# Performance work log

Hardware: AMD Instinct MI355X
Metric: run time of the kernel (lower is better)

## Reference

```python
"""One inference step of a hybrid decoder layer: parallel mLSTM + Mamba-2 SSD head groups (Hymba-style),
each branch carrying its own SiLU gate path, with Gemma-3n-style per-layer input embeddings.

Inputs:
  x_prompt (BATCH, SEQ, D_MODEL), x_sample (DEC_BATCH, DEC_SEQ, D_MODEL)
  p_prompt (DEPTH, BATCH, SEQ, PLE_DIM), p_sample (DEPTH, DEC_BATCH, DEC_SEQ, PLE_DIM)
  state_m_C    (DEPTH, DEC_BATCH, M_HEADS, M_QK_DIM, M_V_DIM)    mLSTM stabilised matrix memory
  state_m_n    (DEPTH, DEC_BATCH, M_HEADS, M_QK_DIM)             mLSTM stabilised normaliser
  state_m_m    (DEPTH, DEC_BATCH, M_HEADS)                       mLSTM running-max stabiliser
  state_m_conv (DEPTH, DEC_BATCH, CONV_K-1, D_M)                 mLSTM q/k short-conv buffer (raw inputs)
  state_s_ssm  (DEPTH, DEC_BATCH, S_HEADS, S_HEAD_DIM, S_STATE)  SSD recurrent state
  state_s_conv (DEPTH, DEC_BATCH, CONV_K-1, CONV_DIM)            SSD x/B/C short-conv buffer (raw inputs)
  followed by the shared weights.
Output tuple:
  (y_prompt (BATCH, SEQ, D_MODEL), y_sample (DEC_BATCH, DEC_SEQ, D_MODEL),
   prompt new states  m_C, m_n, m_m, m_conv, s_ssm, s_conv  (leading DEPTH, BATCH),
   sample new states  m_C, m_n, m_m, m_conv, s_ssm, s_conv  (leading DEPTH, DEC_BATCH))
  each in the layout of the corresponding state_* input.
"""
import math
import jax, jax.numpy as jnp
from jax import lax
import numpy as np

D_MODEL = 4096
BATCH = 4
SEQ = 2048
DEPTH = 1
DEC_BATCH = 128
DEC_SEQ = 4

D_MIX = 2 * D_MODEL
D_M = D_MIX // 2
D_S = D_MIX - D_M
M_HEADS = 8
M_HEAD_IN = D_M // M_HEADS
M_V_DIM = D_M // M_HEADS
M_QK_DIM = M_V_DIM // 2
S_HEAD_DIM = 64
S_HEADS = D_S // S_HEAD_DIM
S_STATE = 128
S_GROUPS = 8
S_HPG = S_HEADS // S_GROUPS
CONV_DIM = D_S + 2 * S_GROUPS * S_STATE
CONV_K = 4
CHUNK = 64
PLE_DIM = 256
GATE_CAP = 15.0
EPS = 1e-6
IN_SIZES = (D_M, D_M, D_M, D_M, M_HEADS, M_HEADS, D_S, CONV_DIM, S_HEADS)
IN_COLS = 4 * D_M + 2 * M_HEADS + D_S + CONV_DIM + S_HEADS


def _rmsnorm(x, g):
    xf = x.astype(jnp.float32)
    y = xf * lax.rsqrt(jnp.mean(xf * xf, axis=-1, keepdims=True) + EPS)
    return (y * g.astype(jnp.float32)).astype(x.dtype)


def _softcap(x):
    return GATE_CAP * jnp.tanh(x / GATE_CAP)


def _causal_conv(u, buf, w, b):
    L = u.shape[1]
    full = jnp.concatenate([buf.astype(u.dtype), u], axis=1)
    y = b
    for j in range(CONV_K):
        y = y + full[:, j:j + L] * w[j]
    return y, full[:, full.shape[1] - (CONV_K - 1):]


def _to_chunks(t, nc, c):
    return jnp.moveaxis(t.reshape(t.shape[0], nc, c, *t.shape[2:]), 1, 0)


def _mlstm(q, k, v, ig, lf, C0, n0, m0):
    bsz, L = q.shape[:2]
    c = math.gcd(L, CHUNK)
    nc = L // c
    causal = jnp.tril(jnp.ones((c, c), dtype=bool))

    def step(carry, inp):
        C, n, m = carry
        qc, kc, vc, igc, lfc = inp
        b = jnp.cumsum(lfc, axis=1)
        dmat = jnp.where(causal[None, :, :, None],
                         b[:, :, None, :] - b[:, None, :, :] + igc[:, None, :, :], -jnp.inf)
        inter = b + m[:, None, :]
        m_t = jnp.maximum(inter, jnp.max(dmat, axis=2))
        w = jnp.exp(dmat - m_t[:, :, None, :])
        a_inter = jnp.exp(inter - m_t)
        s = jnp.einsum('bthd,bshd->btsh', qc, kc) * w
        num = jnp.einsum('btsh,bshv->bthv', s, vc) + a_inter[..., None] * jnp.einsum('bthd,bhdv->bthv', qc, C)
        den = jnp.sum(s, axis=2) + a_inter * jnp.einsum('bthd,bhd->bth', qc, n)
        h = num / jnp.maximum(jnp.abs(den), jnp.exp(-m_t))[..., None]
        b_end = b[:, -1]
        lw = b_end[:, None, :] - b + igc
        m_new = jnp.maximum(b_end + m, jnp.max(lw, axis=1))
        wk = jnp.exp(lw - m_new[:, None, :])
        decay = jnp.exp(b_end + m - m_new)
        C_new = decay[..., None, None] * C + jnp.einsum('bsh,bshd,bshv->bhdv', wk, kc, vc)
        n_new = decay[..., None] * n + jnp.einsum('bsh,bshd->bhd', wk, kc)
        return (C_new, n_new, m_new), h

    f32 = jnp.float32
    xs = tuple(_to_chunks(t.astype(f32), nc, c) for t in (q, k, v, ig, lf))
    (C, n, m), h = lax.scan(step, (C0.astype(f32), n0.astype(f32), m0.astype(f32)), xs)
    return jnp.moveaxis(h, 0, 1).reshape(bsz, L, M_HEADS, M_V_DIM), C, n, m


def _ssd(x, dt, la, bm, cm, h0):
    bsz, L = x.shape[:2]
    c = math.gcd(L, CHUNK)
    nc = L // c
    causal = jnp.tril(jnp.ones((c, c), dtype=bool))

    def step(h, inp):
        xc, dtc, lac, bc, cc = inp
        a = jnp.cumsum(lac, axis=1)
        decay = jnp.exp(jnp.where(causal[None, :, :, None, None], a[:, :, None] - a[:, None], -jnp.inf))
        xdt = xc * dtc[..., None]
        cb = jnp.einsum('btgn,bsgn->btsg', cc, bc)
        y = (jnp.einsum('btsg,btsgr,bsgrp->btgrp', cb, decay, xdt)
             + jnp.exp(a)[..., None] * jnp.einsum('btgn,bgrpn->btgrp', cc, h))
        a_end = a[:, -1]
        h_new = (jnp.exp(a_end)[..., None, None] * h
                 + jnp.einsum('bsgr,bsgrp,bsgn->bgrpn', jnp.exp(a_end[:, None] - a), xdt, bc))
        return h_new, y

    f32 = jnp.float32
    xs = tuple(_to_chunks(t.astype(f32), nc, c) for t in (x, dt, la, bm, cm))
    h, y = lax.scan(step, h0.astype(f32), xs)
    return jnp.moveaxis(y, 0, 1).reshape(bsz, L, S_GROUPS, S_HPG, S_HEAD_DIM), h


def _layer(x, p, m_conv0, m_C0, m_n0, m_m0, s_conv0, s_h0, w):
    (norm_in, w_in, b_ig, b_fg, m_conv_w, m_conv_b, w_q, w_k, m_norm,
     s_conv_w, s_conv_b, dt_bias, a_log, d_skip, s_norm, w_out, ple_proj, ple_gate, ple_norm) = w
    bsz, L, _ = x.shape
    f32 = jnp.float32
    xn = _rmsnorm(x, norm_in)
    proj = xn @ w_in
    u_m, v_m, o_m, z_m, ig, fg, z_s, xbc, dt = jnp.split(proj, np.cumsum(IN_SIZES)[:-1].tolist(), axis=-1)

    uc, m_conv1 = _causal_conv(u_m, m_conv0, m_conv_w, m_conv_b)
    uc = jax.nn.silu(uc).reshape(bsz, L, M_HEADS, M_HEAD_IN)
    q = jnp.einsum('blhe,hed->blhd', uc, w_q)
    k = jnp.einsum('blhe,hed->blhd', uc, w_k) * (M_QK_DIM ** -0.5)
    v = v_m.reshape(bsz, L, M_HEADS, M_V_DIM)
    ig = _softcap(ig.astype(f32) + b_ig)
    lf = jax.nn.log_sigmoid(_softcap(fg.astype(f32) + b_fg))
    hm, m_C1, m_n1, m_m1 = _mlstm(q, k, v, ig, lf, m_C0, m_n0, m_m0)
    hm = jax.nn.sigmoid(o_m.astype(f32)).reshape(bsz, L, M_HEADS, M_V_DIM) * hm
    hm = _rmsnorm(hm, m_norm.reshape(M_HEADS, M_V_DIM)).reshape(bsz, L, D_M).astype(x.dtype)
    hm = hm * jax.nn.silu(z_m)

    xc, s_conv1 = _causal_conv(xbc, s_conv0, s_conv_w, s_conv_b)
    xc = jax.nn.silu(xc)
    xs, bm, cm = jnp.split(xc, [D_S, D_S + S_GROUPS * S_STATE], axis=-1)
    xs = xs.reshape(bsz, L, S_GROUPS, S_HPG, S_HEAD_DIM).astype(f32)
    bm = bm.reshape(bsz, L, S_GROUPS, S_STATE)
    cm = cm.reshape(bsz, L, S_GROUPS, S_STATE)
    dt = jax.nn.softplus(dt.astype(f32) + dt_bias).reshape(bsz, L, S_GROUPS, S_HPG)
    a = -jnp.exp(a_log.astype(f32)).reshape(S_GROUPS, S_HPG)
    ys, s_h1 = _ssd(xs, dt, dt * a, bm, cm, s_h0.reshape(bsz, S_GROUPS, S_HPG, S_HEAD_DIM, S_STATE))
    ys = ys + d_skip.astype(f32).reshape(S_GROUPS, S_HPG, 1) * xs
    ys = ys.reshape(bsz, L, D_S).astype(x.dtype) * jax.nn.silu(z_s)
    ys = _rmsnorm(ys.reshape(bsz, L, S_GROUPS, D_S // S_GROUPS),
                  s_norm.reshape(S_GROUPS, D_S // S_GROUPS)).reshape(bsz, L, D_S)

    x = x + jnp.concatenate([hm, ys], axis=-1) @ w_out
    gate = jax.nn.sigmoid(_rmsnorm(x, ple_norm) @ ple_gate)
    x = x + gate * (p.astype(x.dtype) @ ple_proj)
    return x, (m_C1, m_n1, m_m1, m_conv1, s_h1.reshape(bsz, S_HEADS, S_HEAD_DIM, S_STATE), s_conv1)


def setup_inputs(seed: int = 0) -> dict:
    key = jax.random.key(seed)
    ks = jax.random.split(key, 32)
    nrm = jax.random.normal
    f32 = jnp.float32
    dt0 = jnp.exp(jax.random.uniform(ks[20], (DEPTH, S_HEADS), f32, math.log(1e-3), math.log(1e-1)))
    return {
        "x_prompt": nrm(ks[0], (BATCH, SEQ, D_MODEL), f32),
        "x_sample": nrm(ks[1], (DEC_BATCH, DEC_SEQ, D_MODEL), f32),
        "p_prompt": nrm(ks[2], (DEPTH, BATCH, SEQ, PLE_DIM), f32),
        "p_sample": nrm(ks[3], (DEPTH, DEC_BATCH, DEC_SEQ, PLE_DIM), f32),
        "state_m_C": 0.05 * nrm(ks[4], (DEPTH, DEC_BATCH, M_HEADS, M_QK_DIM, M_V_DIM), f32),
        "state_m_n": 0.05 * nrm(ks[5], (DEPTH, DEC_BATCH, M_HEADS, M_QK_DIM), f32),
        "state_m_m": nrm(ks[6], (DEPTH, DEC_BATCH, M_HEADS), f32),
        "state_m_conv": nrm(ks[7], (DEPTH, DEC_BATCH, CONV_K - 1, D_M), f32),
        "state_s_ssm": 0.1 * nrm(ks[8], (DEPTH, DEC_BATCH, S_HEADS, S_HEAD_DIM, S_STATE), f32),
        "state_s_conv": nrm(ks[9], (DEPTH, DEC_BATCH, CONV_K - 1, CONV_DIM), f32),
        "norm_in": 1.0 + 0.02 * nrm(ks[10], (DEPTH, D_MODEL), f32),
        "w_in": nrm(ks[11], (DEPTH, D_MODEL, IN_COLS), f32) * D_MODEL ** -0.5,
        "b_ig": -1.0 + 0.5 * nrm(ks[12], (DEPTH, M_HEADS), f32),
        "b_fg": 3.0 + 0.5 * nrm(ks[13], (DEPTH, M_HEADS), f32),
        "m_conv_w": 0.5 * nrm(ks[14], (DEPTH, CONV_K, D_M), f32),
        "m_conv_b": 0.02 * nrm(ks[15], (DEPTH, D_M), f32),
        "w_q": nrm(ks[16], (DEPTH, M_HEADS, M_HEAD_IN, M_QK_DIM), f32) * M_HEAD_IN ** -0.5,
        "w_k": nrm(ks[17], (DEPTH, M_HEADS, M_HEAD_IN, M_QK_DIM), f32) * M_HEAD_IN ** -0.5,
        "m_norm": 1.0 + 0.02 * nrm(ks[18], (DEPTH, D_M), f32),
        "s_conv_w": 0.5 * nrm(ks[19], (DEPTH, CONV_K, CONV_DIM), f32),
        "s_conv_b": 0.02 * nrm(ks[21], (DEPTH, CONV_DIM), f32),
        "dt_bias": dt0 + jnp.log(-jnp.expm1(-dt0)),
        "a_log": jnp.log(jax.random.uniform(ks[22], (DEPTH, S_HEADS), f32, 1.0, 16.0)),
        "d_skip": 1.0 + 0.1 * nrm(ks[23], (DEPTH, S_HEADS), f32),
        "s_norm": 1.0 + 0.02 * nrm(ks[24], (DEPTH, D_S), f32),
        "w_out": nrm(ks[25], (DEPTH, D_MIX, D_MODEL), f32) * D_MIX ** -0.5,
        "ple_proj": nrm(ks[26], (DEPTH, PLE_DIM, D_MODEL), f32) * PLE_DIM ** -0.5,
        "ple_gate": nrm(ks[27], (DEPTH, D_MODEL, D_MODEL), f32) * D_MODEL ** -0.5,
        "ple_norm": 1.0 + 0.02 * nrm(ks[28], (DEPTH, D_MODEL), f32),
        "final_norm": 1.0 + 0.02 * nrm(ks[29], (D_MODEL,), f32),
    }


def reference(x_prompt, x_sample, p_prompt, p_sample, state_m_C, state_m_n, state_m_m, state_m_conv,
              state_s_ssm, state_s_conv, norm_in, w_in, b_ig, b_fg, m_conv_w, m_conv_b, w_q, w_k, m_norm,
              s_conv_w, s_conv_b, dt_bias, a_log, d_skip, s_norm, w_out, ple_proj, ple_gate, ple_norm,
              final_norm):
    f32 = jnp.float32
    bp = x_prompt.shape[0]
    yp, ysm = x_prompt, x_sample
    new_p = [[] for _ in range(6)]
    new_s = [[] for _ in range(6)]
    for i in range(DEPTH):
        w = (norm_in[i], w_in[i], b_ig[i], b_fg[i], m_conv_w[i], m_conv_b[i], w_q[i], w_k[i], m_norm[i],
             s_conv_w[i], s_conv_b[i], dt_bias[i], a_log[i], d_skip[i], s_norm[i], w_out[i],
             ple_proj[i], ple_gate[i], ple_norm[i])
        yp, sp = _layer(yp, p_prompt[i],
                        jnp.zeros((bp, CONV_K - 1, D_M), x_prompt.dtype),
                        jnp.zeros((bp, M_HEADS, M_QK_DIM, M_V_DIM), f32),
                        jnp.zeros((bp, M_HEADS, M_QK_DIM), f32),
                        jnp.full((bp, M_HEADS), -jnp.inf, f32),
                        jnp.zeros((bp, CONV_K - 1, CONV_DIM), x_prompt.dtype),
                        jnp.zeros((bp, S_HEADS, S_HEAD_DIM, S_STATE), f32), w)
        ysm, ss = _layer(ysm, p_sample[i], state_m_conv[i], state_m_C[i], state_m_n[i], state_m_m[i],
                         state_s_conv[i], state_s_ssm[i], w)
        for lst, st in zip(new_p, sp):
            lst.append(st)
        for lst, st in zip(new_s, ss):
            lst.append(st)
    y_prompt = _rmsnorm(yp, final_norm)
    y_sample = _rmsnorm(ysm, final_norm)
    p_C, p_n, p_m, p_mconv, p_ssm, p_sconv = (jnp.stack(l) for l in new_p)
    s_C, s_n, s_m, s_mconv, s_ssm, s_sconv = (jnp.stack(l) for l in new_s)
    return (y_prompt, y_sample, p_C, p_n, p_m, p_mconv, p_ssm, p_sconv, s_C, s_n, s_m, s_mconv, s_ssm, s_sconv)
```

## Files before the change

kernel.hip:

```cpp
#include <hip/hip_runtime.h>
#include <cstdio>

#ifndef PROBE_DUP
#define PROBE_DUP -1
#endif
#ifndef MK_N_LAUNCHES
#define MK_N_LAUNCHES 1
#endif

#define GAS __attribute__((address_space(1)))
#define LAS __attribute__((address_space(3)))
typedef unsigned short bf16;
typedef unsigned v4u __attribute__((ext_vector_type(4)));
typedef unsigned v2u __attribute__((ext_vector_type(2)));
typedef float f32x4 __attribute__((ext_vector_type(4)));
typedef float f32x2 __attribute__((ext_vector_type(2)));
typedef short bf16x8 __attribute__((ext_vector_type(8)));

constexpr int NWAVES = 8, NTHREADS = 512;
constexpr int MTOK = 8704, MPR = 8192, DM = 4096, SEQ = 2048;
constexpr int NPROJ = 26624, NW1 = 26880, INCOLS = 26704;
constexpr float EPS = 1e-6f;
enum { I_XP = 0, I_XS, I_PP, I_PS, I_MC, I_MN, I_MM, I_MCONV, I_SSSM, I_SCONV, I_NORMIN, I_WIN, I_BIG, I_BFG, I_MCW, I_MCB, I_WQ, I_WK, I_MNORM,
       I_SCW, I_SCB, I_DTB, I_ALOG, I_DSKIP, I_SNORM, I_WOUT, I_PLEPROJ, I_PLEGATE, I_PLENORM, I_FNORM, N_IN };
constexpr size_t O_Y = 0, O_PC = 35651584, O_PN = 39845888, O_PM = 39854080, O_PMCONV = 39854112, O_PSSM = 39903264, O_PSCONV = 42000416,
                 O_SC = 42074144, O_SN = 176291872, O_SM = 176554016, O_SMCONV = 176555040, O_SSSM = 178127904, O_SSCONV = 245236768, O_END = 247596064;
constexpr size_t MiB = 1u << 20;
constexpr size_t WS_CTL = 0, CTL_ZERO_BYTES = 4 * MiB;
constexpr size_t WS_NRM = 1 * MiB, WS_RS1 = 2 * MiB, WS_RS2 = 2 * MiB + 65536;
constexpr size_t WS_W1T = 4 * MiB, WS_W2T = 214 * MiB, WS_WGT = 278 * MiB, WS_WPT = 310 * MiB, WS_WQK = 312 * MiB, WS_XN = 316 * MiB, WS_PB = 384 * MiB,
                 WS_PROJ = 389 * MiB, WS_GATES = 831 * MiB, WS_UC = 840 * MiB, WS_QK = 908 * MiB, WS_XBC = 976 * MiB, WS_MG = 1078 * MiB, WS_SG = 1080 * MiB,
                 WS_MIX = 1085 * MiB, WS_X1 = 1221 * MiB, WS_X1G = 1357 * MiB, WS_PPB = 1425 * MiB,
                 WS_KWT = 1493 * MiB, WS_XWT = 1525 * MiB, WS_BMT = 1589 * MiB, WS_KWS = 1605 * MiB, WS_NALL = 1606 * MiB, WS_DENI = 1607 * MiB, WS_CS = 1608 * MiB, WS_MPD = 1609 * MiB, WS_END = 1610 * MiB;
constexpr size_t WS_NUMI = WS_UC, WS_INTER = WS_XN, WS_YI = WS_W1T, WS_YS = WS_W1T + 64 * MiB, WS_VT = WS_W1T + 128 * MiB;
constexpr int CW_TMO = 0, CW_BAR = 4096;
constexpr int LDSCTL_OFF = 131072, LDS_BYTES = 147456;

__device__ __forceinline__ unsigned f2bf(float f) { unsigned u = __builtin_bit_cast(unsigned, f); return (u + 0x7fffu + ((u >> 16) & 1u)) >> 16; }
typedef __bf16 bf16x2_t __attribute__((ext_vector_type(2)));
__device__ __forceinline__ unsigned pk2(float lo, float hi) { const f32x2 v = {lo, hi}; return __builtin_bit_cast(unsigned, __builtin_convertvector(v, bf16x2_t)); }
__device__ __forceinline__ float bflo(unsigned w) { return __builtin_bit_cast(float, w << 16); }
__device__ __forceinline__ float bfhi(unsigned w) { return __builtin_bit_cast(float, w & 0xffff0000u); }
__device__ __forceinline__ float bf2f(bf16 b) { return __builtin_bit_cast(float, (unsigned)b << 16); }
__device__ __forceinline__ float sigm(float x) { return 1.f / (1.f + __expf(-x)); }
__device__ __forceinline__ float silu(float x) { return x / (1.f + __expf(-x)); }
__device__ __forceinline__ float softplus(float x) { return fmaxf(x, 0.f) + log1pf(__expf(-fabsf(x))); }
__device__ __forceinline__ float softcap(float x) { return 15.f * tanhf(x * (1.f / 15.f)); }
__device__ __forceinline__ float wave_sum(float v) {
#pragma unroll
    for (int o = 1; o < 64; o <<= 1) v += __shfl_xor(v, o);
    return v;
}
#define LDS_WAIT() asm volatile("s_waitcnt lgkmcnt(0)" ::: "memory")

namespace pg8 {
constexpr int BM = 256, BK = 64, HALF = 128, HTB = HALF * BK * 2, STAGE_BYTES = 8 * HTB, NXCD = 8, WGM = 8;
__host__ __device__ __forceinline__ int lds_byte(int r, int c) { const int st = (r >> 4) * 2 + (c >> 5), rr = r & 15, cc = c & 31, ob = rr * 64 + cc * 2; return st * 1024 + (ob ^ (((ob >> 9) & 1) << 5)); }
__host__ __device__ __forceinline__ void stage_rc(int b, int& R, int& C) { const int st = b / 1024, sb = b % 1024, swz = sb ^ (((sb >> 9) & 1) << 5); R = (st >> 1) * 16 + swz / 64; C = (st & 1) * 32 + (swz % 64) / 2; }
__host__ __device__ __forceinline__ int perm32(int rho) { const int n = rho >> 4, i = rho & 15; return 8 * (i >> 2) + 4 * n + (i & 3); }
struct Unit { int pm, pn; };
struct Gemm { const bf16* A; const bf16* Bt; int lda, ldb, K; };
struct Order {
    int nM, nN, nwg, G, c, kshift, kmul, rep;
    __device__ void init(int nM_, int nN_, int G_, int c_, int kshift_ = 0, int kmul_ = 0, int rep_ = 1) { nM = nM_; nN = nN_; nwg = nM * nN; G = G_; c = c_; kshift = kshift_; kmul = kmul_; rep = rep_; }
    __device__ bool next(int i, Unit& u) const {
        const int L = i * G + c; if (L >= nwg * rep) return false;
        int wgid = (rep == 1) ? L : (L % nwg); { const int q = nwg / NXCD, r = nwg % NXCD, xcd = wgid % NXCD, off = wgid / NXCD; wgid = (xcd < r ? xcd * (q + 1) : r * (q + 1) + (xcd - r) * q) + off; }
        const int nig = WGM * nN, gid = wgid / nig, fm = gid * WGM, gsz = (nM - fm) < WGM ? (nM - fm) : WGM;
        u.pm = fm + ((wgid % nig) % gsz); u.pn = (wgid % nig) / gsz; return true;
    }
    __device__ __forceinline__ int a_koff(const Unit& u) const { return (u.pn >> kshift) * kmul; }
    __device__ __forceinline__ void a_ready(const Unit&) const {}
    __device__ __forceinline__ void done(const Unit&) const {}
};

template <class Epi, class Sched, bool ALIGN_EPI = true>
__device__ __forceinline__ void gemm_phase(LAS unsigned char* lds, const Gemm g, const Sched& S, const Epi& E) {
    const int tid = threadIdx.x, wid = __builtin_amdgcn_readfirstlane(tid >> 6), lane = tid & 63, wr = wid >> 2, wc = wid & 3, fr = lane & 15, fq = lane >> 4;
    const int K = g.K, nt = K / BK;
    unsigned voffA[2], voffB[2];
#pragma unroll
    for (int i = 0; i < 2; ++i) { int R, C; stage_rc(tid * 16 + i * 8192, R, C); const int Rb = Epi::PERM ? ((R & ~31) + perm32(R & 31)) : R;
        voffA[i] = (unsigned)(R * g.lda + C) * 2u; voffB[i] = (unsigned)(Rb * g.ldb + C) * 2u; }
    const size_t kstep = (size_t)(BK * 2);
    const size_t hstepA = (size_t)HALF * g.lda * 2, hstepB = (size_t)HALF * g.ldb * 2;
    const size_t tstepA = 2 * hstepA, tstepB = 2 * hstepB;
    const unsigned ldsw = (unsigned)wid * 1024u;
    const int aoff = lds_byte(wr * 64 + fr, fq * 8), boff = lds_byte(wc * 32 + fr, fq * 8);
#define PG8_SA(b, h) (((b) * 2 + (h)) * HTB)
#define PG8_SB(b, h) ((4 + (b) * 2 + (h)) * HTB)
#define PG8_STAGE(bufoff, gbase, voff) do { _Pragma("unroll") for (int _i = 0; _i < 2; ++_i) \
        __builtin_amdgcn_global_load_lds((const unsigned*)((const char*)(gbase) + (voff)[_i]), (LAS unsigned*)(lds + (bufoff) + ldsw + _i * 8192), 16, 0, 0); } while (0)
#define PG8_LDA(dst, b, h) do { _Pragma("unroll") for (int m = 0; m < 4; ++m) _Pragma("unroll") for (int k = 0; k < 2; ++k) dst[m][k] = *(const LAS bf16x8*)(lds + PG8_SA(b, h) + aoff + m * 2048 + k * 1024); } while (0)
#define PG8_LDB(dst, b, h) do { _Pragma("unroll") for (int n = 0; n < 2; ++n) _Pragma("unroll") for (int k = 0; k < 2; ++k) dst[n][k] = *(const LAS bf16x8*)(lds + PG8_SB(b, h) + boff + n * 2048 + k * 1024); } while (0)
#define PG8_MMA(ai, bj, At, Bt) do { __builtin_amdgcn_s_setprio(1); _Pragma("unroll") for (int m = 0; m < 4; ++m) _Pragma("unroll") for (int n = 0; n < 2; ++n) _Pragma("unroll") for (int k = 0; k < 2; ++k) \
        acc[ai][bj][m][n] = __builtin_amdgcn_mfma_f32_16x16x32_bf16(Bt[n][k], At[m][k], acc[ai][bj][m][n], 0, 0, 0); __builtin_amdgcn_s_setprio(0); } while (0)
#define PG8_WAIT_V(n) asm volatile("s_waitcnt vmcnt(" #n ")" ::: "memory")
#define PG8_WAIT_L(n) asm volatile("s_waitcnt lgkmcnt(" #n ")" ::: "memory")
#define PG8_BAR __builtin_amdgcn_s_barrier()
#define PG8_SCHED __builtin_amdgcn_sched_barrier(0)
    Unit cur, nxt; int ui = 0;
    if (!S.next(0, cur)) return;
    f32x4 acc[2][2][4][2];
#pragma unroll
    for (int a = 0; a < 2; ++a)
#pragma unroll
        for (int b = 0; b < 2; ++b)
#pragma unroll
            for (int m = 0; m < 4; ++m)
#pragma unroll
                for (int n = 0; n < 2; ++n) acc[a][b][m][n] = (f32x4){0.f, 0.f, 0.f, 0.f};
    bf16x8 At[4][2], B0[2][2], B1[2][2];
    const char* cA = (const char*)g.A + (size_t)cur.pm * tstepA + (size_t)S.a_koff(cur) * 2; const char* cB = (const char*)g.Bt + (size_t)cur.pn * tstepB;
    S.a_ready(cur);
    PG8_STAGE(PG8_SB(0, 0), cB, voffB); PG8_STAGE(PG8_SB(0, 1), cB + hstepB, voffB); PG8_STAGE(PG8_SA(0, 0), cA, voffA); PG8_STAGE(PG8_SA(0, 1), cA + hstepA, voffA);
    if (wr == 1) PG8_BAR;
    PG8_WAIT_V(2); PG8_BAR;
    PG8_STAGE(PG8_SB(1, 0), cB + kstep, voffB); PG8_STAGE(PG8_SA(1, 0), cA + kstep, voffA); PG8_STAGE(PG8_SB(1, 1), cB + hstepB + kstep, voffB);
    PG8_WAIT_V(6); PG8_BAR;
    for (;;) {
        const bool has_next = S.next(ui + 1, nxt);
        const char* nA = has_next ? (const char*)g.A + (size_t)nxt.pm * tstepA + (size_t)S.a_koff(nxt) * 2 : cA; const char* nB = has_next ? (const char*)g.Bt + (size_t)nxt.pn * tstepB : cB;
        for (int t = 0; t < nt; t += 2) {
            const bool last = (t == nt - 2);
            const char* a1 = cA + (size_t)(t + 1) * kstep;
            const char* a2 = last ? nA : cA + (size_t)(t + 2) * kstep; const char* b2 = last ? nB : cB + (size_t)(t + 2) * kstep;
            const char* a3 = a2 + kstep; const char* b3 = b2 + kstep;
            if (last && has_next) S.a_ready(nxt);
            PG8_LDB(B0, 0, 0); PG8_LDB(B1, 0, 1); PG8_SCHED; PG8_LDA(At, 0, 0); PG8_STAGE(PG8_SA(1, 1), a1 + hstepA, voffA);
            PG8_WAIT_V(8); PG8_WAIT_L(0); PG8_BAR; PG8_MMA(0, 0, At, B0); PG8_MMA(0, 1, At, B1); PG8_BAR; PG8_SCHED;
            PG8_LDA(At, 0, 1); PG8_STAGE(PG8_SB(0, 0), b2, voffB); PG8_STAGE(PG8_SB(0, 1), b2 + hstepB, voffB); PG8_STAGE(PG8_SA(0, 0), a2, voffA);
            PG8_WAIT_V(8); PG8_WAIT_L(0); PG8_BAR; PG8_MMA(1, 0, At, B0); PG8_MMA(1, 1, At, B1); PG8_BAR; PG8_SCHED;
            PG8_LDB(B0, 1, 0); PG8_LDB(B1, 1, 1); PG8_SCHED; PG8_LDA(At, 1, 0); PG8_STAGE(PG8_SA(0, 1), a2 + hstepA, voffA);
            PG8_WAIT_V(8); PG8_WAIT_L(0); PG8_BAR; PG8_MMA(0, 0, At, B0); PG8_MMA(0, 1, At, B1); PG8_BAR; PG8_SCHED;
            PG8_LDA(At, 1, 1); PG8_STAGE(PG8_SB(1, 0), b3, voffB); PG8_STAGE(PG8_SB(1, 1), b3 + hstepB, voffB); PG8_STAGE(PG8_SA(1, 0), a3, voffA);
            PG8_WAIT_V(8); PG8_WAIT_L(0); PG8_BAR; PG8_MMA(1, 0, At, B0); PG8_MMA(1, 1, At, B1); PG8_BAR; PG8_SCHED;
        }
        if constexpr (ALIGN_EPI) { if (wr == 0) PG8_BAR; }
        E(acc, cur, wr, wc, fr, fq); S.done(cur);
        if (!has_next) break;
#pragma unroll
        for (int a = 0; a < 2; ++a)
#pragma unroll
            for (int b = 0; b < 2; ++b)
#pragma unroll
                for (int m = 0; m < 4; ++m)
#pragma unroll
                    for (int n = 0; n < 2; ++n) acc[a][b][m][n] = (f32x4){0.f, 0.f, 0.f, 0.f};
        cur = nxt; cA = nA; cB = nB; ++ui;
        if constexpr (ALIGN_EPI) { if (wr == 1) PG8_BAR; }
    }
    PG8_WAIT_V(0);
    if constexpr (!ALIGN_EPI) { if (wr == 0) PG8_BAR; }
    PG8_BAR;
#undef PG8_SA
#undef PG8_SB
#undef PG8_STAGE
#undef PG8_LDA
#undef PG8_LDB
#undef PG8_MMA
#undef PG8_WAIT_V
#undef PG8_WAIT_L
#undef PG8_BAR
#undef PG8_SCHED
}

struct EpiBf16 {
    static constexpr bool PERM = true;
    bf16* O; int ldc;
    __device__ __forceinline__ void operator()(const f32x4 (&acc)[2][2][4][2], const Unit& u, int wr, int wc, int fr, int fq) const {
        const int row0 = u.pm * BM + wr * 64 + fr, col0 = u.pn * BM + wc * 32 + 8 * fq;
#pragma unroll
        for (int ai = 0; ai < 2; ++ai)
#pragma unroll
            for (int m = 0; m < 4; ++m) { bf16* rowp = O + (size_t)(row0 + ai * HALF + m * 16) * ldc + col0;
#pragma unroll
                for (int bj = 0; bj < 2; ++bj) { const f32x4 v0 = acc[ai][bj][m][0], v1 = acc[ai][bj][m][1];
                    v4u w; w.x = pk2(v0[0], v0[1]); w.y = pk2(v0[2], v0[3]); w.z = pk2(v1[0], v1[1]); w.w = pk2(v1[2], v1[3]);
                    *(v4u*)(rowp + bj * HALF) = w; } }
    }
};
struct EpiProj {
    static constexpr bool PERM = true;
    bf16* O; float* Gt;
    __device__ __forceinline__ void operator()(const f32x4 (&acc)[2][2][4][2], const Unit& u, int wr, int wc, int fr, int fq) const {
        const int row0 = u.pm * BM + wr * 64 + fr;
        if (u.pn < 104) {
            const int col0 = u.pn * BM + wc * 32 + 8 * fq;
#pragma unroll
            for (int ai = 0; ai < 2; ++ai)
#pragma unroll
                for (int m = 0; m < 4; ++m) { bf16* rowp = O + (size_t)(row0 + ai * HALF + m * 16) * NPROJ + col0;
#pragma unroll
                    for (int bj = 0; bj < 2; ++bj) { const f32x4 v0 = acc[ai][bj][m][0], v1 = acc[ai][bj][m][1];
                        v4u w; w.x = pk2(v0[0], v0[1]); w.y = pk2(v0[2], v0[3]); w.z = pk2(v1[0], v1[1]); w.w = pk2(v1[2], v1[3]);
                        *(v4u*)(rowp + bj * HALF) = w; } }
        } else {
            const int col0 = wc * 32 + 8 * fq;
#pragma unroll
            for (int ai = 0; ai < 2; ++ai)
#pragma unroll
                for (int m = 0; m < 4; ++m) { float* rowp = Gt + (size_t)(row0 + ai * HALF + m * 16) * 256 + col0;
#pragma unroll
                    for (int bj = 0; bj < 2; ++bj)
#pragma unroll
                        for (int n = 0; n < 2; ++n) *(f32x4*)(rowp + bj * HALF + 4 * n) = acc[ai][bj][m][n]; }
        }
    }
};
struct EpiX1 {
    static constexpr bool PERM = false;
    const float* xp; const float* xs; const float* gn; float* X1; bf16* X1G; float* RS; float ssw;
    __device__ __forceinline__ void operator()(const f32x4 (&acc)[2][2][4][2], const Unit& u, int wr, int wc, int fr, int fq) const {
        const int row0 = u.pm * BM + wr * 64 + fr, col0 = u.pn * BM + wc * 32 + 4 * fq;
#pragma unroll
        for (int ai = 0; ai < 2; ++ai)
#pragma unroll
            for (int m = 0; m < 4; ++m) { const int row = row0 + ai * HALF + m * 16;
                const float* xrow = (row < MPR ? xp + (size_t)row * DM : xs + (size_t)(row - MPR) * DM) + col0; const size_t off = (size_t)row * DM + col0; float ss = 0.f;
#pragma unroll
                for (int bj = 0; bj < 2; ++bj)
#pragma unroll
                    for (int n = 0; n < 2; ++n) { const int co = bj * HALF + n * 16; const f32x4 v = *(const f32x4*)(xrow + co) + acc[ai][bj][m][n];
                        *(f32x4*)(X1 + off + co) = v; ss += (v[0] * v[0] + v[1] * v[1]) + (v[2] * v[2] + v[3] * v[3]);
                        const f32x4 gv = *(const f32x4*)(gn + col0 + co); v2u w; w.x = pk2(v[0] * gv[0], v[1] * gv[1]); w.y = pk2(v[2] * gv[2], v[3] * gv[3]);
                        *(v2u*)(X1G + off + co) = w; }
                ss += __shfl_xor(ss, 16); ss += __shfl_xor(ss, 32);
                if (fq == 0) atomicAdd(RS + row, ss * ssw); }
    }
};
struct EpiGate {
    static constexpr bool PERM = false;
    const float* X1; const bf16* PP; const float* RS1; float* out; float* RS2; float ssw;
    __device__ __forceinline__ void operator()(const f32x4 (&acc)[2][2][4][2], const Unit& u, int wr, int wc, int fr, int fq) const {
        const int row0 = u.pm * BM + wr * 64 + fr, col0 = u.pn * BM + wc * 32 + 4 * fq;
#pragma unroll
        for (int ai = 0; ai < 2; ++ai)
#pragma unroll
            for (int m = 0; m < 4; ++m) { const int row = row0 + ai * HALF + m * 16; const size_t off = (size_t)row * DM + col0; float ss = 0.f;
                const float rstd = rsqrtf(RS1[row] * (1.f / DM) + EPS);
#pragma unroll
                for (int bj = 0; bj < 2; ++bj)
#pragma unroll
                    for (int n = 0; n < 2; ++n) { const int co = bj * HALF + n * 16; const f32x4 a = acc[ai][bj][m][n] * rstd; const v2u pw = *(const v2u*)(PP + off + co);
                        const f32x4 x1 = *(const f32x4*)(X1 + off + co); f32x4 v;
                        v[0] = x1[0] + sigm(a[0]) * bflo(pw.x); v[1] = x1[1] + sigm(a[1]) * bfhi(pw.x); v[2] = x1[2] + sigm(a[2]) * bflo(pw.y); v[3] = x1[3] + sigm(a[3]) * bfhi(pw.y);
                        *(f32x4*)(out + off + co) = v; ss += (v[0] * v[0] + v[1] * v[1]) + (v[2] * v[2] + v[3] * v[3]); }
                ss += __shfl_xor(ss, 16); ss += __shfl_xor(ss, 32);
                if (fq == 0) atomicAdd(RS2 + row, ss * ssw); }
    }
};
}

#define XB_TMO      128
#define XB_XCNT(j)  (256  + 64 * (j))
#define XB_XSUB(j)  (1280 + 64 * (j))
#define XB_XGEN(j)  (2304 + 64 * (j))
#define XB_TOP      3328
#define XB_TOPGEN   3392
#define XCD_BAR_WORDS 3456
#define XB_SPIN_CAP (1u << 18)
__device__ __forceinline__ unsigned xb_ld(unsigned* p)              { return __hip_atomic_load(p, __ATOMIC_RELAXED, __HIP_MEMORY_SCOPE_AGENT); }
__device__ __forceinline__ unsigned xb_add(unsigned* p, unsigned v) { return __hip_atomic_fetch_add(p, v, __ATOMIC_RELAXED, __HIP_MEMORY_SCOPE_AGENT); }
__device__ __forceinline__ unsigned xb_xcc_id() { return (unsigned)__builtin_amdgcn_s_getreg((3 << 11) | 20) & 0xFu; }
#define XB_SPIN(cond, bar) do { unsigned _sp = 0; while (cond) { __builtin_amdgcn_s_sleep(1); \
    if ((++_sp & 255u) == 0u) { if (xb_ld(&(bar)[XB_TMO])) break; if (_sp > XB_SPIN_CAP) { atomicAdd(&(bar)[XB_TMO], 1u); break; } } } } while (0)
struct XcdBarrier { unsigned* bar; unsigned x; volatile LAS unsigned* st; };
__device__ __forceinline__ XcdBarrier xcd_barrier_post(unsigned* bar, volatile LAS unsigned* st) {
    XcdBarrier b; b.bar = bar; b.x = xb_xcc_id(); b.st = st;
    if (threadIdx.x == 0) (void)xb_add(&bar[XB_XCNT(b.x)], 1u);
    return b;
}
__device__ __forceinline__ void xcd_barrier_complete(unsigned* bar, unsigned x, unsigned& nloc, unsigned& nx) {
    const unsigned G = gridDim.x * gridDim.y * gridDim.z;
    unsigned sum, cnt, mine, sp = 0u;
    for (;;) {
        sum = 0u; cnt = 0u; mine = 0u;
#pragma unroll
        for (unsigned j = 0; j < 16; ++j) { const unsigned c = xb_ld(&bar[XB_XCNT(j)]); sum += c; cnt += (c > 0u) ? 1u : 0u; mine = (j == x) ? c : mine; }
        if (sum == G) break;
        __builtin_amdgcn_s_sleep(1);
        if ((++sp & 255u) == 0u) { if (xb_ld(&bar[XB_TMO])) break; if (sp > XB_SPIN_CAP) { atomicAdd(&bar[XB_TMO], 1u); break; } }
    }
    nloc = mine > 0u ? mine : 1u; nx = cnt > 0u ? cnt : 1u;
}
__device__ __forceinline__ void xcd_barrier(const XcdBarrier& b) {
    asm volatile("s_waitcnt vmcnt(0)" ::: "memory");
    __syncthreads();
    if (threadIdx.x == 0) {
        unsigned* bar = b.bar;
        __builtin_amdgcn_s_waitcnt(0);
        unsigned nloc = b.st[0], nx = b.st[1];
        if (nloc == 0u) { xcd_barrier_complete(bar, b.x, nloc, nx); b.st[0] = nloc; b.st[1] = nx; }
        const unsigned old = xb_add(&bar[XB_XSUB(b.x)], 1u);
        const unsigned gen = old / nloc;
        if (old + 1u == (gen + 1u) * nloc) {
            __builtin_amdgcn_fence(__ATOMIC_RELEASE, "agent");
            asm volatile("s_waitcnt vmcnt(0)" ::: "memory");
            const unsigned og = xb_add(&bar[XB_TOP], 1u);
            const unsigned tg = og / nx;
            if (og + 1u == (tg + 1u) * nx) xb_add(&bar[XB_TOPGEN], 1u);
            else XB_SPIN(xb_ld(&bar[XB_TOPGEN]) == tg, bar);
            __builtin_amdgcn_fence(__ATOMIC_ACQUIRE, "agent");
            xb_add(&bar[XB_XGEN(b.x)], 1u);
            asm volatile("s_waitcnt vmcnt(0)" ::: "memory");
        } else {
            XB_SPIN(xb_ld(&bar[XB_XGEN(b.x)]) == gen, bar);
            __builtin_amdgcn_fence(__ATOMIC_ACQUIRE, "agent");
            asm volatile("s_waitcnt vmcnt(0)" ::: "memory");
        }
    }
    __syncthreads();
}

struct Args { const float* in[N_IN]; float* out; unsigned char* ws; int ph_lo, ph_hi; };

template <int K>
__device__ __forceinline__ f32x4 mma_nt(const LAS bf16* X, int ldx, const LAS bf16* Y, int ldy, f32x4 acc, int lane) {
    const int r = lane & 15, kq = (lane >> 4) * 8;
#pragma unroll
    for (int k0 = 0; k0 < K; k0 += 32) {
        const bf16x8 a = *(const LAS bf16x8*)(X + r * ldx + k0 + kq);
        const bf16x8 b = *(const LAS bf16x8*)(Y + r * ldy + k0 + kq);
        acc = __builtin_amdgcn_mfma_f32_16x16x32_bf16(a, b, acc, 0, 0, 0);
    }
    return acc;
}

__device__ __forceinline__ int w1_colmap(int n) { return n < 16384 ? n : (n < 26624 ? n + 16 : (n < 26640 ? n - 26624 + 16384 : (n < INCOLS ? n : -1))); }
template <bool MAP>
__device__ __forceinline__ void transpose_item(const float* W, int ldw, bf16* WT, int ldt, int k0, int n0, LAS float* scr, int lane, float scale) {
    const int nn = n0 + (lane & 31); const int oc = MAP ? w1_colmap(nn) : nn;
    const float* src = W + (size_t)k0 * ldw + (oc >= 0 ? oc : 0);
#pragma unroll 8
    for (int i = 0; i < 32; ++i) { const int kk = 2 * i + (lane >> 5); const float v = src[(size_t)kk * ldw]; scr[kk * 33 + (lane & 31)] = (oc >= 0) ? v * scale : 0.f; }
    LDS_WAIT(); asm volatile("" ::: "memory");
    const int c = lane & 7;
#pragma unroll
    for (int j = 0; j < 4; ++j) { const int n = (lane >> 3) + 8 * j; const LAS float* s = scr + (8 * c) * 33 + n;
        v4u o; o.x = pk2(s[0 * 33], s[1 * 33]); o.y = pk2(s[2 * 33], s[3 * 33]); o.z = pk2(s[4 * 33], s[5 * 33]); o.w = pk2(s[6 * 33], s[7 * 33]);
        *(v4u*)(WT + (size_t)(n0 + n) * ldt + k0 + 8 * c) = o; }
    LDS_WAIT(); asm volatile("" ::: "memory");
}
__device__ __forceinline__ void p0_prologue(const Args& A, LAS unsigned char* lds, int gw, int NGW, int lane, int wave) {
    LAS float* scr = (LAS float*)(lds + wave * 16384);
    unsigned char* ws = A.ws;
    constexpr int I1 = 64 * 840, I2 = 128 * 128, I3 = 64 * 128, I4 = 4 * 128, I5 = 1024;
    for (int it = gw; it < I1 + I2 + I3 + I4 + I5; it += NGW) {
        int r = it;
        if (r < I1) { transpose_item<true>(A.in[I_WIN], INCOLS, (bf16*)(ws + WS_W1T), DM, (r / 840) * 64, (r % 840) * 32, scr, lane, 1.f); continue; } r -= I1;
        if (r < I2) { transpose_item<false>(A.in[I_WOUT], DM, (bf16*)(ws + WS_W2T), 8192, (r / 128) * 64, (r % 128) * 32, scr, lane, 1.f); continue; } r -= I2;
        if (r < I3) { transpose_item<false>(A.in[I_PLEGATE], DM, (bf16*)(ws + WS_WGT), DM, (r / 128) * 64, (r % 128) * 32, scr, lane, 1.f); continue; } r -= I3;
        if (r < I4) { transpose_item<false>(A.in[I_PLEPROJ], DM, (bf16*)(ws + WS_WPT), 256, (r / 128) * 64, (r % 128) * 32, scr, lane, 1.f); continue; } r -= I4;
        { const int hw = r >> 6, h = hw >> 1, which = hw & 1, q = r & 63;
          const float* W = (which ? A.in[I_WK] : A.in[I_WQ]) + (size_t)h * 512 * 256;
          transpose_item<false>(W, 256, (bf16*)(ws + WS_WQK) + (size_t)(h * 512 + which * 256) * 512, 512, (q >> 3) * 64, (q & 7) * 32, scr, lane, which ? 0.0625f : 1.f); }
    }
    const float* gn = A.in[I_NORMIN];
    for (int m = gw; m < MTOK; m += NGW) {
        const float* xrow = m < MPR ? A.in[I_XP] + (size_t)m * DM : A.in[I_XS] + (size_t)(m - MPR) * DM;
        f32x4 v[16]; float s = 0.f;
#pragma unroll
        for (int j = 0; j < 16; ++j) { v[j] = ((const f32x4*)xrow)[lane + 64 * j]; s += (v[j][0] * v[j][0] + v[j][1] * v[j][1]) + (v[j][2] * v[j][2] + v[j][3] * v[j][3]); }
        const float rstd = rsqrtf(wave_sum(s) * (1.f / DM) + EPS);
        bf16* orow = (bf16*)(ws + WS_XN) + (size_t)m * DM;
#pragma unroll
        for (int j = 0; j < 16; ++j) { const f32x4 g4 = ((const f32x4*)gn)[lane + 64 * j]; v2u w; w.x = pk2(v[j][0] * rstd * g4[0], v[j][1] * rstd * g4[1]); w.y = pk2(v[j][2] * rstd * g4[2], v[j][3] * rstd * g4[3]);
            ((v2u*)orow)[lane + 64 * j] = w; }
    }
    { const int gt = gw * 64 + lane, NGT = NGW * 64;
      for (int i = gt; i < MTOK * 32; i += NGT) { const int row = i >> 5, c8 = (i & 31) * 8;
          const float* src = (row < MPR ? A.in[I_PP] + (size_t)row * 256 : A.in[I_PS] + (size_t)(row - MPR) * 256) + c8;
          const f32x4 a = *(const f32x4*)src, b = *(const f32x4*)(src + 4);
          v4u w; w.x = pk2(a[0], a[1]); w.y = pk2(a[2], a[3]); w.z = pk2(b[0], b[1]); w.w = pk2(b[2], b[3]);
          *(v4u*)((bf16*)(ws + WS_PB) + (size_t)row * 256 + c8) = w; } }
}

template <int NCH, int NT, bool PROMPT>
__device__ __forceinline__ void conv_part(const bf16* src  , const float* state_in, const float* w, const float* bias, bf16* dst, float* out_state, int gt, int NGT) {
    constexpr int CG = NCH / 8, NBLK = PROMPT ? SEQ / NT : 1, NSEQ = PROMPT ? 4 : 128;
    for (int it = gt; it < NSEQ * NBLK * CG; it += NGT) {
        const int cg = it % CG, q = it / CG, seq = q / NBLK, blk = q % NBLK, c0 = cg * 8;
        const int row0 = PROMPT ? seq * SEQ + blk * NT : MPR + seq * 4;
        v4u rows[NT]; float win[3][8];
#pragma unroll
        for (int i = 0; i < NT; ++i) rows[i] = *(const v4u*)(src + (size_t)(row0 + i) * NPROJ + c0);
        if (PROMPT) {
#pragma unroll
            for (int j = 0; j < 3; ++j) { v4u v = (v4u){0u, 0u, 0u, 0u}; if (blk != 0) v = *(const v4u*)(src + (size_t)(row0 - 3 + j) * NPROJ + c0);
                win[j][0] = bflo(v.x); win[j][1] = bfhi(v.x); win[j][2] = bflo(v.y); win[j][3] = bfhi(v.y); win[j][4] = bflo(v.z); win[j][5] = bfhi(v.z); win[j][6] = bflo(v.w); win[j][7] = bfhi(v.w); }
        } else {
#pragma unroll
            for (int j = 0; j < 3; ++j) { const float* sp = state_in + ((size_t)seq * 3 + j) * NCH + c0; const f32x4 a = *(const f32x4*)sp, b = *(const f32x4*)(sp + 4);
#pragma unroll
                for (int e = 0; e < 4; ++e) { win[j][e] = a[e]; win[j][4 + e] = b[e]; } }
        }
        float wv[4][8], bv[8];
#pragma unroll
        for (int j = 0; j < 4; ++j) { const f32x4 a = *(const f32x4*)(w + j * NCH + c0), b = *(const f32x4*)(w + j * NCH + c0 + 4);
#pragma unroll
            for (int e = 0; e < 4; ++e) { wv[j][e] = a[e]; wv[j][4 + e] = b[e]; } }
        { const f32x4 a = *(const f32x4*)(bias + c0), b = *(const f32x4*)(bias + c0 + 4);
#pragma unroll
          for (int e = 0; e < 4; ++e) { bv[e] = a[e]; bv[4 + e] = b[e]; } }
#pragma unroll
        for (int i = 0; i < NT; ++i) {
            const v4u v = rows[i];
            const float cur[8] = {bflo(v.x), bfhi(v.x), bflo(v.y), bfhi(v.y), bflo(v.z), bfhi(v.z), bflo(v.w), bfhi(v.w)};
            float y[8];
#pragma unroll
            for (int e = 0; e < 8; ++e) { y[e] = silu(bv[e] + wv[0][e] * win[0][e] + wv[1][e] * win[1][e] + wv[2][e] * win[2][e] + wv[3][e] * cur[e]); win[0][e] = win[1][e]; win[1][e] = win[2][e]; win[2][e] = cur[e]; }
            v4u o; o.x = pk2(y[0], y[1]); o.y = pk2(y[2], y[3]); o.z = pk2(y[4], y[5]); o.w = pk2(y[6], y[7]);
            *(v4u*)(dst + (size_t)(row0 + i) * NCH + c0) = o;
        }
        if (!PROMPT || blk == NBLK - 1) { float* op = out_state + (size_t)seq * 3 * NCH + c0;
#pragma unroll
            for (int j = 0; j < 3; ++j) { *(f32x4*)(op + j * NCH) = (f32x4){win[j][0], win[j][1], win[j][2], win[j][3]}; *(f32x4*)(op + j * NCH + 4) = (f32x4){win[j][4], win[j][5], win[j][6], win[j][7]}; } }
    }
}
template <int W> __device__ __forceinline__ float scan_add(float v, int lane) {
#pragma unroll
    for (int o = 1; o < W; o <<= 1) { const float t = __shfl_up(v, o, W); if ((lane & (W - 1)) >= o) v += t; }
    return v;
}
template <int W> __device__ __forceinline__ float scan_max(float v, int lane) {
#pragma unroll
    for (int o = 1; o < W; o <<= 1) { const float t = __shfl_up(v, o, W); if ((lane & (W - 1)) >= o) v = fmaxf(v, t); }
    return v;
}
__device__ __forceinline__ void gate_scans(const Args& A, int gw, int NGW, int lane) {
    const float* GT = (const float*)(A.ws + WS_GATES);
    f32x4* MG = (f32x4*)(A.ws + WS_MG); f32x2* SG = (f32x2*)(A.ws + WS_SG); f32x2* CS = (f32x2*)(A.ws + WS_CS);
    for (int it = gw; it < 512; it += NGW) {
        if (it < 128) {
            const int seq = it >> 5, c = it & 31, row = seq * SEQ + c * 64 + lane;
            const f32x4 g0 = *(const f32x4*)(GT + (size_t)row * 256), g1 = *(const f32x4*)(GT + (size_t)row * 256 + 4), g2 = *(const f32x4*)(GT + (size_t)row * 256 + 8), g3 = *(const f32x4*)(GT + (size_t)row * 256 + 12);
            const float gi[8] = {g0[0], g0[1], g0[2], g0[3], g1[0], g1[1], g1[2], g1[3]}, gf[8] = {g2[0], g2[1], g2[2], g2[3], g3[0], g3[1], g3[2], g3[3]};
#pragma unroll
            for (int h = 0; h < 8; ++h) {
                const float ig = softcap(gi[h] + A.in[I_BIG][h]), lf = -softplus(-softcap(gf[h] + A.in[I_BFG][h]));
                const float bc = scan_add<64>(lf, lane), g = ig - bc, gmax = scan_max<64>(g, lane);
                MG[(size_t)row * 8 + h] = (f32x4){bc, g, gmax, 0.f};
                if (lane == 63) CS[(seq * 8 + h) * 32 + c] = (f32x2){bc, gmax};
            }
        } else if (it < 256) {
            const int seq = it - 128, h = (lane >> 2) & 7, t = lane & 3, row = MPR + seq * 4 + t;
            const float m = A.in[I_MM][seq * 8 + h];
            const float ig = softcap(GT[(size_t)row * 256 + h] + A.in[I_BIG][h]), lf = -softplus(-softcap(GT[(size_t)row * 256 + 8 + h] + A.in[I_BFG][h]));
            const float bc = scan_add<4>(lf, lane), g = ig - bc, gmax = scan_max<4>(g, lane);
            const float mm = fmaxf(m, gmax), alpha = -mm, a = __expf(m - mm), ex = __expf(alpha - bc);
            if (lane < 32) { MG[(size_t)row * 8 + h] = (f32x4){alpha, g, a, ex}; if (t == 3) A.out[O_SM + seq * 8 + h] = bc + mm; }
        } else if (it < 384) {
            const int q = it - 256, seq = q >> 5, c = q & 31, hd = lane, rowb = seq * SEQ + c * 64;
            const float dtb = A.in[I_DTB][hd], Aneg = -__expf(A.in[I_ALOG][hd]); float ac = 0.f;
#pragma unroll 8
            for (int t = 0; t < 64; ++t) { const float dt = softplus(GT[(size_t)(rowb + t) * 256 + 16 + hd] + dtb); ac += dt * Aneg; SG[(size_t)(rowb + t) * 64 + hd] = (f32x2){dt, ac}; }
        } else {
            const int seq = it - 384, hd = lane; const float dtb = A.in[I_DTB][hd], Aneg = -__expf(A.in[I_ALOG][hd]); float ac = 0.f;
#pragma unroll
            for (int t = 0; t < 4; ++t) { const int row = MPR + seq * 4 + t; const float dt = softplus(GT[(size_t)row * 256 + 16 + hd] + dtb); ac += dt * Aneg; SG[(size_t)row * 64 + hd] = (f32x2){dt, ac}; }
        }
    }
}
__device__ __forceinline__ void mlstm_m_carry(const Args& A, int lane) {
    if (lane < 32) { const f32x2* CS = (const f32x2*)(A.ws + WS_CS); f32x2* MPD = (f32x2*)(A.ws + WS_MPD); float m = -INFINITY;
        for (int c = 0; c < 32; ++c) { const f32x2 cs = CS[lane * 32 + c]; const float mm = fmaxf(m, cs[1]); MPD[lane * 32 + c] = (f32x2){m, __expf(m - mm)}; m = cs[0] + mm; }
        A.out[O_PM + lane] = m; }
}

__device__ __forceinline__ bf16x8 as_bf16x8(v4u v) { return __builtin_bit_cast(bf16x8, v); }
__device__ __forceinline__ f32x4 mfma16(bf16x8 a, bf16x8 b, f32x4 c) { return __builtin_amdgcn_mfma_f32_16x16x32_bf16(a, b, c, 0, 0, 0); }
__device__ __forceinline__ v4u pack8(f32x4 a, f32x4 b) { v4u r; r.x = pk2(a[0], a[1]); r.y = pk2(a[2], a[3]); r.z = pk2(b[0], b[1]); r.w = pk2(b[2], b[3]); return r; }
__device__ __forceinline__ float sum8bf(v4u v) { return ((bflo(v.x) + bfhi(v.x)) + (bflo(v.y) + bfhi(v.y))) + ((bflo(v.z) + bfhi(v.z)) + (bflo(v.w) + bfhi(v.w))); }

constexpr int M1_Q = 0, M1_K = 33792, M1_VT = 70656, M1_P = 107520, M1_G = 116736;
__device__ __forceinline__ void m1_unit(const Args& A, LAS unsigned char* lds, int unit, int tid, int lane, int wave) {
    const int bh = unit >> 5, c = unit & 31, b = bh >> 3, h = bh & 7, row0 = b * SEQ + c * 64;
    LAS bf16* Qs = (LAS bf16*)(lds + M1_Q); LAS bf16* Ks = (LAS bf16*)(lds + M1_K); LAS bf16* Kw = Ks; LAS bf16* Vt = (LAS bf16*)(lds + M1_VT); LAS bf16* Ps = (LAS bf16*)(lds + M1_P);
    LAS float* aS = (LAS float*)(lds + M1_G); LAS float* gS = aS + 64; LAS float* wkS = aS + 128;
    const bf16* QK = (const bf16*)(A.ws + WS_QK); const bf16* PROJ = (const bf16*)(A.ws + WS_PROJ); const f32x4* MG = (const f32x4*)(A.ws + WS_MG); const f32x2* MPD = (const f32x2*)(A.ws + WS_MPD);
    bf16* NUMI = (bf16*)(A.ws + WS_NUMI); bf16* KWT = (bf16*)(A.ws + WS_KWT) + (size_t)unit * 16384; bf16* VTG = (bf16*)(A.ws + WS_VT) + (size_t)unit * 32768;
    float* KWS = (float*)(A.ws + WS_KWS); float* DENI = (float*)(A.ws + WS_DENI);
    const int l4 = lane >> 4, l15 = lane & 15;
    v4u vr0[4], vr1[4];
#pragma unroll
    for (int i = 0; i < 4; ++i) { const int piece = tid + NTHREADS * i, r = piece >> 5, cc = piece & 31;
        const bf16* sp = QK + (size_t)(row0 + r) * DM + h * 512 + cc * 8;
        const v4u q = *(const v4u*)sp, k = *(const v4u*)(sp + 256);
        const bf16* vp = PROJ + (size_t)(row0 + r) * NPROJ + 4096 + h * 512 + cc * 8;
        vr0[i] = *(const v4u*)vp; vr1[i] = *(const v4u*)(vp + 256);
        *(LAS v4u*)(Qs + r * 264 + cc * 8) = q; *(LAS v4u*)(Ks + r * 264 + cc * 8) = k; }
    if (tid < 64) { const f32x4 mg = MG[(size_t)(row0 + tid) * 8 + h]; const float mp = MPD[unit][0]; aS[tid] = -fmaxf(mp, mg[2]); gS[tid] = mg[1]; }
#define M1_VT_WRITE(vr) do { _Pragma("unroll") for (int i = 0; i < 4; ++i) { const int piece = tid + NTHREADS * i, r = piece >> 5, cc = piece & 31; const unsigned w_[4] = {vr[i].x, vr[i].y, vr[i].z, vr[i].w}; \
        _Pragma("unroll") for (int e = 0; e < 4; ++e) { Vt[(cc * 8 + 2 * e) * 72 + r] = (bf16)(w_[e] & 0xffffu); Vt[(cc * 8 + 2 * e + 1) * 72 + r] = (bf16)(w_[e] >> 16); } } } while (0)
    M1_VT_WRITE(vr0);
    __syncthreads();
    if (tid < 64) wkS[tid] = __expf(aS[63] + gS[tid]);
    { const int mt = wave >> 1;
#pragma unroll
      for (int e = 0; e < 2; ++e) { const int nt = (wave & 1) * 2 + e;
          const f32x4 acc = mma_nt<256>(Qs + mt * 16 * 264, 264, Ks + nt * 16 * 264, 264, (f32x4){0.f, 0.f, 0.f, 0.f}, lane);
#pragma unroll
          for (int i = 0; i < 4; ++i) { const int t = mt * 16 + 4 * l4 + i, s = nt * 16 + l15;
              const float p = (s <= t) ? acc[i] * __expf(aS[t] + gS[s]) : 0.f; Ps[t * 72 + s] = (bf16)f2bf(p); } } }
    unsigned kreg[4][4];
#pragma unroll
    for (int i = 0; i < 4; ++i) { const int pair = tid + NTHREADS * i, d = pair & 255, sg = pair >> 8;
#pragma unroll
        for (int e = 0; e < 4; ++e) kreg[i][e] = (unsigned)Ks[(sg * 8 + 2 * e) * 264 + d] | ((unsigned)Ks[(sg * 8 + 2 * e + 1) * 264 + d] << 16); }
    __syncthreads();
#pragma unroll
    for (int i = 0; i < 4; ++i) { const int pair = tid + NTHREADS * i, d = pair & 255, sg = pair >> 8; v4u w;
        w.x = pk2(bflo(kreg[i][0]) * wkS[sg * 8 + 0], bfhi(kreg[i][0]) * wkS[sg * 8 + 1]); w.y = pk2(bflo(kreg[i][1]) * wkS[sg * 8 + 2], bfhi(kreg[i][1]) * wkS[sg * 8 + 3]);
        w.z = pk2(bflo(kreg[i][2]) * wkS[sg * 8 + 4], bfhi(kreg[i][2]) * wkS[sg * 8 + 5]); w.w = pk2(bflo(kreg[i][3]) * wkS[sg * 8 + 6], bfhi(kreg[i][3]) * wkS[sg * 8 + 7]);
        *(LAS v4u*)(Kw + d * 72 + sg * 8) = w; }
    { const int t = tid >> 3, sg = tid & 7; float ps = sum8bf(*(const LAS v4u*)(Ps + t * 72 + sg * 8));
      ps += __shfl_xor(ps, 1); ps += __shfl_xor(ps, 2); ps += __shfl_xor(ps, 4);
      if (sg == 0) DENI[(size_t)(row0 + t) * 8 + h] = ps; }
    __syncthreads();
#define M1_NUMI(hf) do { const int tt = wave & 3, vbase = (wave >> 2) * 8; \
        _Pragma("unroll") for (int i = 0; i < 8; ++i) { const int vtile = vbase + i; \
            const f32x4 acc = mma_nt<64>(Vt + vtile * 16 * 72, 72, Ps + tt * 16 * 72, 72, (f32x4){0.f, 0.f, 0.f, 0.f}, lane); \
            v2u w_; w_.x = pk2(acc[0], acc[1]); w_.y = pk2(acc[2], acc[3]); \
            *(v2u*)(NUMI + (size_t)(row0 + tt * 16 + l15) * DM + h * 512 + (hf) * 256 + vtile * 16 + 4 * l4) = w_; } } while (0)
#define M1_VT_EXPORT(hf) do { _Pragma("unroll") for (int i = 0; i < 4; ++i) { const int pair = tid + NTHREADS * i, v = pair >> 3, sg = pair & 7; \
            *(v4u*)(VTG + (size_t)((hf) * 256 + v) * 64 + sg * 8) = *(const LAS v4u*)(Vt + v * 72 + sg * 8); } } while (0)
    M1_NUMI(0);
#pragma unroll
    for (int i = 0; i < 4; ++i) { const int pair = tid + NTHREADS * i, d = pair >> 3, sg = pair & 7; *(v4u*)(KWT + (size_t)d * 64 + sg * 8) = *(const LAS v4u*)(Kw + d * 72 + sg * 8); }
    if (tid < 256) { float s = 0.f;
#pragma unroll
        for (int i = 0; i < 8; ++i) s += sum8bf(*(const LAS v4u*)(Kw + tid * 72 + i * 8));
        KWS[(size_t)unit * 256 + tid] = s; }
    M1_VT_EXPORT(0);
    __syncthreads();
    M1_VT_WRITE(vr1);
    __syncthreads();
    M1_NUMI(1);
    M1_VT_EXPORT(1);
    __syncthreads();
#undef M1_VT_WRITE
#undef M1_NUMI
#undef M1_VT_EXPORT
}

constexpr int S1_C = 0, S1_B = 17408, S1_CB = 0, S1_BT = 34816, S1_XT = 53248, S1_DT = 126976, S1_AC = 129024;
__device__ __forceinline__ void s1_unit(const Args& A, LAS unsigned char* lds, int unit, int tid, int lane, int wave) {
    const int bg = unit >> 5, c = unit & 31, b = bg >> 3, g = bg & 7, row0 = b * SEQ + c * 64;
    LAS bf16* Cs = (LAS bf16*)(lds + S1_C); LAS bf16* Bs = (LAS bf16*)(lds + S1_B); LAS float* CBs = (LAS float*)(lds + S1_CB); LAS bf16* Bt = (LAS bf16*)(lds + S1_BT); LAS bf16* Xt = (LAS bf16*)(lds + S1_XT);
    LAS float* dtS = (LAS float*)(lds + S1_DT); LAS float* acS = (LAS float*)(lds + S1_AC);
    const bf16* XBC = (const bf16*)(A.ws + WS_XBC); const f32x2* SG = (const f32x2*)(A.ws + WS_SG);
    bf16* YI = (bf16*)(A.ws + WS_YI); bf16* BMT = (bf16*)(A.ws + WS_BMT) + (size_t)unit * 8192; bf16* XWT = (bf16*)(A.ws + WS_XWT);
    const int l4 = lane >> 4, l15 = lane & 15;
#pragma unroll
    for (int i = 0; i < 2; ++i) { const int piece = tid + NTHREADS * i, r = piece >> 4, cc = piece & 15;
        const bf16* sp = XBC + (size_t)(row0 + r) * 6144 + 4096 + g * 128 + cc * 8;
        const v4u bm = *(const v4u*)sp, cm = *(const v4u*)(sp + 1024);
        *(LAS v4u*)(Cs + r * 136 + cc * 8) = cm; *(LAS v4u*)(Bs + r * 136 + cc * 8) = bm;
        const unsigned w[4] = {bm.x, bm.y, bm.z, bm.w};
#pragma unroll
        for (int e = 0; e < 4; ++e) { Bt[(cc * 8 + 2 * e) * 72 + r] = (bf16)(w[e] & 0xffffu); Bt[(cc * 8 + 2 * e + 1) * 72 + r] = (bf16)(w[e] >> 16); } }
#pragma unroll
    for (int i = 0; i < 8; ++i) { const int piece = tid + NTHREADS * i, r = piece >> 6, cc = piece & 63;
        const v4u xv = *(const v4u*)(XBC + (size_t)(row0 + r) * 6144 + g * 512 + cc * 8); const unsigned w[4] = {xv.x, xv.y, xv.z, xv.w};
#pragma unroll
        for (int e = 0; e < 4; ++e) { Xt[(cc * 8 + 2 * e) * 72 + r] = (bf16)(w[e] & 0xffffu); Xt[(cc * 8 + 2 * e + 1) * 72 + r] = (bf16)(w[e] >> 16); } }
    { const int hh = tid >> 6, t = tid & 63; const f32x2 sg = SG[(size_t)(row0 + t) * 64 + g * 8 + hh]; dtS[hh * 64 + t] = sg[0]; acS[hh * 64 + t] = sg[1]; }
    __syncthreads();
    f32x4 cb[2];
    { const int mt = wave >> 1;
#pragma unroll
      for (int e = 0; e < 2; ++e) { const int nt = (wave & 1) * 2 + e; cb[e] = mma_nt<128>(Cs + mt * 16 * 136, 136, Bs + nt * 16 * 136, 136, (f32x4){0.f, 0.f, 0.f, 0.f}, lane); } }
    __syncthreads();
    { const int mt = wave >> 1;
#pragma unroll
      for (int e = 0; e < 2; ++e) { const int nt = (wave & 1) * 2 + e;
#pragma unroll
          for (int i = 0; i < 4; ++i) CBs[(mt * 16 + 4 * l4 + i) * 68 + nt * 16 + l15] = cb[e][i]; } }
#pragma unroll
    for (int i = 0; i < 2; ++i) { const int pair = tid + NTHREADS * i, n = pair >> 3, sg = pair & 7; *(v4u*)(BMT + (size_t)n * 64 + sg * 8) = *(const LAS v4u*)(Bt + n * 72 + sg * 8); }
    __syncthreads();
    { const int hh = wave, head = g * 8 + hh; const float a_end = acS[hh * 64 + 63];
      bf16* xw = XWT + (size_t)((b * 64 + head) * 32 + c) * 4096;
#pragma unroll
      for (int i = 0; i < 8; ++i) { const int piece = lane + 64 * i, p = piece >> 3, sg = piece & 7; const v4u xv = *(const LAS v4u*)(Xt + (hh * 64 + p) * 72 + sg * 8);
          float wg[8];
#pragma unroll
          for (int e = 0; e < 8; ++e) wg[e] = dtS[hh * 64 + sg * 8 + e] * __expf(a_end - acS[hh * 64 + sg * 8 + e]);
          v4u o; o.x = pk2(bflo(xv.x) * wg[0], bfhi(xv.x) * wg[1]); o.y = pk2(bflo(xv.y) * wg[2], bfhi(xv.y) * wg[3]); o.z = pk2(bflo(xv.z) * wg[4], bfhi(xv.z) * wg[5]); o.w = pk2(bflo(xv.w) * wg[6], bfhi(xv.w) * wg[7]);
          *(v4u*)(xw + (size_t)p * 64 + sg * 8) = o; }
#pragma unroll
      for (int tt = 0; tt < 4; ++tt) { const int t = tt * 16 + l15; const float act = acS[hh * 64 + t];
          bf16x8 Y[2];
#pragma unroll
          for (int ks = 0; ks < 2; ++ks) { const int s0 = 32 * ks + 8 * l4; const f32x4 c0 = *(const LAS f32x4*)(CBs + t * 68 + s0), c1 = *(const LAS f32x4*)(CBs + t * 68 + s0 + 4); float gv[8];
#pragma unroll
              for (int e = 0; e < 8; ++e) { const int s = s0 + e; const float cbv = e < 4 ? c0[e & 3] : c1[e & 3]; gv[e] = (s <= t) ? cbv * __expf(act - acS[hh * 64 + s]) * dtS[hh * 64 + s] : 0.f; }
              v4u yv; yv.x = pk2(gv[0], gv[1]); yv.y = pk2(gv[2], gv[3]); yv.z = pk2(gv[4], gv[5]); yv.w = pk2(gv[6], gv[7]); Y[ks] = as_bf16x8(yv); }
#pragma unroll
          for (int pt = 0; pt < 4; ++pt) { f32x4 acc = (f32x4){0.f, 0.f, 0.f, 0.f};
#pragma unroll
              for (int ks = 0; ks < 2; ++ks) acc = mfma16(*(const LAS bf16x8*)(Xt + (hh * 64 + pt * 16 + l15) * 72 + 32 * ks + 8 * l4), Y[ks], acc);
              v2u w; w.x = pk2(acc[0], acc[1]); w.y = pk2(acc[2], acc[3]);
              *(v2u*)(YI + (size_t)(row0 + t) * DM + head * 64 + pt * 16 + 4 * l4) = w; } } }
    __syncthreads();
}

__device__ __forceinline__ void nscan_item(const Args& A, int bh, int tid) {
    if (tid < 256) { const float* KWS = (const float*)(A.ws + WS_KWS); const f32x2* MPD = (const f32x2*)(A.ws + WS_MPD); float* NALL = (float*)(A.ws + WS_NALL);
        float kw[32], dc[32];
#pragma unroll
        for (int c = 0; c < 32; ++c) { kw[c] = KWS[(size_t)(bh * 32 + c) * 256 + tid]; dc[c] = MPD[bh * 32 + c][1]; }
        float n = 0.f;
#pragma unroll
        for (int c = 0; c < 32; ++c) { NALL[(size_t)(bh * 32 + c) * 256 + tid] = n; n = dc[c] * n + kw[c]; }
        A.out[O_PN + bh * 256 + tid] = n; }
}

constexpr int M2_Q = 0, M2_KW = 33792, M2_VT = 70656;
__device__ __forceinline__ void m2_item(const Args& A, LAS unsigned char* lds, int item, int tid, int lane, int wave) {
    const int bh = item >> 2, j = item & 3, b = bh >> 3, h = bh & 7;
    LAS bf16* Qs = (LAS bf16*)(lds + M2_Q); LAS bf16* Kw = (LAS bf16*)(lds + M2_KW); LAS bf16* Vt = (LAS bf16*)(lds + M2_VT);
    const bf16* QK = (const bf16*)(A.ws + WS_QK); const bf16* KWT = (const bf16*)(A.ws + WS_KWT); const bf16* VTG = (const bf16*)(A.ws + WS_VT); const f32x2* MPD = (const f32x2*)(A.ws + WS_MPD);
    bf16* INTER = (bf16*)(A.ws + WS_INTER);
    const int l4 = lane >> 4, l15 = lane & 15;
    f32x4 acc[16];
#pragma unroll
    for (int i = 0; i < 16; ++i) acc[i] = (f32x4){0.f, 0.f, 0.f, 0.f};
    v4u rq[4], rk[4], rv[2]; float dnext;
#define M2_LOAD(cc_) do { const int r0_ = b * SEQ + (cc_) * 64; const size_t un_ = (size_t)(bh * 32 + (cc_)); \
        _Pragma("unroll") for (int i = 0; i < 4; ++i) { const int piece = tid + NTHREADS * i; rq[i] = *(const v4u*)(QK + (size_t)(r0_ + (piece >> 5)) * DM + h * 512 + (piece & 31) * 8); rk[i] = *(const v4u*)(KWT + un_ * 16384 + (size_t)piece * 8); } \
        _Pragma("unroll") for (int i = 0; i < 2; ++i) { const int piece = tid + NTHREADS * i; rv[i] = *(const v4u*)(VTG + un_ * 32768 + (size_t)(j * 128) * 64 + (size_t)piece * 8); } \
        dnext = MPD[un_][1]; } while (0)
    M2_LOAD(0);
    for (int c = 0; c < 32; ++c) {
        const int row0 = b * SEQ + c * 64;
#pragma unroll
        for (int i = 0; i < 4; ++i) { const int piece = tid + NTHREADS * i; *(LAS v4u*)(Qs + (piece >> 5) * 264 + (piece & 31) * 8) = rq[i]; *(LAS v4u*)(Kw + (piece >> 3) * 72 + (piece & 7) * 8) = rk[i]; }
#pragma unroll
        for (int i = 0; i < 2; ++i) { const int piece = tid + NTHREADS * i; *(LAS v4u*)(Vt + (piece >> 3) * 72 + (piece & 7) * 8) = rv[i]; }
        const float decay = dnext;
        if (c < 31) M2_LOAD(c + 1);
        __syncthreads();
        f32x4 ia[4];
#pragma unroll
        for (int tt = 0; tt < 4; ++tt) ia[tt] = (f32x4){0.f, 0.f, 0.f, 0.f};
#pragma unroll
        for (int ks = 0; ks < 8; ++ks) { const bf16x8 X = as_bf16x8(pack8(acc[2 * ks], acc[2 * ks + 1]));
#pragma unroll
            for (int tt = 0; tt < 4; ++tt) { const LAS bf16* qp = Qs + (tt * 16 + l15) * 264 + 32 * ks + 4 * l4; const v2u y0 = *(const LAS v2u*)qp, y1 = *(const LAS v2u*)(qp + 16);
                ia[tt] = mfma16(X, as_bf16x8((v4u){y0.x, y0.y, y1.x, y1.y}), ia[tt]); } }
#pragma unroll
        for (int tt = 0; tt < 4; ++tt) { v2u w; w.x = pk2(ia[tt][0], ia[tt][1]); w.y = pk2(ia[tt][2], ia[tt][3]);
            *(v2u*)(INTER + (size_t)(row0 + tt * 16 + l15) * DM + h * 512 + j * 128 + wave * 16 + 4 * l4) = w; }
        bf16x8 yv[2];
#pragma unroll
        for (int ks = 0; ks < 2; ++ks) yv[ks] = *(const LAS bf16x8*)(Vt + (wave * 16 + l15) * 72 + ks * 32 + l4 * 8);
#pragma unroll
        for (int dt = 0; dt < 16; ++dt) { acc[dt] = acc[dt] * decay;
#pragma unroll
            for (int ks = 0; ks < 2; ++ks) acc[dt] = mfma16(*(const LAS bf16x8*)(Kw + (dt * 16 + l15) * 72 + ks * 32 + l4 * 8), yv[ks], acc[dt]); }
        __syncthreads();
    }
#undef M2_LOAD
    float* pC = A.out + O_PC + (size_t)(bh * 256) * 512 + j * 128 + wave * 16 + l15;
#pragma unroll
    for (int dt = 0; dt < 16; ++dt)
#pragma unroll
        for (int i = 0; i < 4; ++i) pC[(size_t)(dt * 16 + 4 * l4 + i) * 512] = acc[dt][i];
}

constexpr int S2_C = 0, S2_BT = 17408, S2_XW = 35840;
__device__ __forceinline__ void s2_item(const Args& A, LAS unsigned char* lds, int item, int tid, int lane, int wave) {
    const int b = item >> 5, pair = item & 31, hsel = wave >> 2, head = pair * 2 + hsel, g = pair >> 2, pt = wave & 3;
    LAS bf16* Cs = (LAS bf16*)(lds + S2_C); LAS bf16* Bt = (LAS bf16*)(lds + S2_BT); LAS bf16* Xw = (LAS bf16*)(lds + S2_XW);
    const bf16* XBC = (const bf16*)(A.ws + WS_XBC); const bf16* BMT = (const bf16*)(A.ws + WS_BMT); const bf16* XWT = (const bf16*)(A.ws + WS_XWT); const f32x2* SG = (const f32x2*)(A.ws + WS_SG);
    bf16* YS = (bf16*)(A.ws + WS_YS);
    const int l4 = lane >> 4, l15 = lane & 15;
    f32x4 acc[8];
#pragma unroll
    for (int i = 0; i < 8; ++i) acc[i] = (f32x4){0.f, 0.f, 0.f, 0.f};
    v4u rc[2], rb[2], rx[2]; float enext;
#define S2_LOAD(cc_) do { const int r0_ = b * SEQ + (cc_) * 64; \
        _Pragma("unroll") for (int i = 0; i < 2; ++i) { const int piece = tid + NTHREADS * i; rc[i] = *(const v4u*)(XBC + (size_t)(r0_ + (piece >> 4)) * 6144 + 5120 + g * 128 + (piece & 15) * 8); \
            rb[i] = *(const v4u*)(BMT + (size_t)((b * 8 + g) * 32 + (cc_)) * 8192 + (size_t)piece * 8); \
            rx[i] = *(const v4u*)(XWT + (size_t)((b * 64 + pair * 2 + (piece >> 9)) * 32 + (cc_)) * 4096 + (size_t)(piece & 511) * 8); } \
        enext = __expf(SG[(size_t)(r0_ + 63) * 64 + head][1]); } while (0)
    S2_LOAD(0);
    for (int c = 0; c < 32; ++c) {
        const int row0 = b * SEQ + c * 64;
#pragma unroll
        for (int i = 0; i < 2; ++i) { const int piece = tid + NTHREADS * i; *(LAS v4u*)(Cs + (piece >> 4) * 136 + (piece & 15) * 8) = rc[i]; *(LAS v4u*)(Bt + (piece >> 3) * 72 + (piece & 7) * 8) = rb[i]; *(LAS v4u*)(Xw + (piece >> 3) * 72 + (piece & 7) * 8) = rx[i]; }
        const float ea = enext;
        if (c < 31) S2_LOAD(c + 1);
        __syncthreads();
        f32x4 ia[4];
#pragma unroll
        for (int tt = 0; tt < 4; ++tt) ia[tt] = (f32x4){0.f, 0.f, 0.f, 0.f};
#pragma unroll
        for (int ks = 0; ks < 4; ++ks) { const bf16x8 X = as_bf16x8(pack8(acc[2 * ks], acc[2 * ks + 1]));
#pragma unroll
            for (int tt = 0; tt < 4; ++tt) { const LAS bf16* cp = Cs + (tt * 16 + l15) * 136 + 32 * ks + 4 * l4; const v2u y0 = *(const LAS v2u*)cp, y1 = *(const LAS v2u*)(cp + 16);
                ia[tt] = mfma16(X, as_bf16x8((v4u){y0.x, y0.y, y1.x, y1.y}), ia[tt]); } }
#pragma unroll
        for (int tt = 0; tt < 4; ++tt) { v2u w; w.x = pk2(ia[tt][0], ia[tt][1]); w.y = pk2(ia[tt][2], ia[tt][3]);
            *(v2u*)(YS + (size_t)(row0 + tt * 16 + l15) * DM + head * 64 + pt * 16 + 4 * l4) = w; }
        bf16x8 yv[2];
#pragma unroll
        for (int ks = 0; ks < 2; ++ks) yv[ks] = *(const LAS bf16x8*)(Xw + (hsel * 64 + pt * 16 + l15) * 72 + ks * 32 + l4 * 8);
#pragma unroll
        for (int nt = 0; nt < 8; ++nt) { acc[nt] = acc[nt] * ea;
#pragma unroll
            for (int ks = 0; ks < 2; ++ks) acc[nt] = mfma16(*(const LAS bf16x8*)(Bt + (nt * 16 + l15) * 72 + ks * 32 + l4 * 8), yv[ks], acc[nt]); }
        __syncthreads();
    }
#undef S2_LOAD
    float* pH = A.out + O_PSSM + (size_t)((b * 64 + head) * 64 + pt * 16 + l15) * 128 + 4 * l4;
#pragma unroll
    for (int nt = 0; nt < 8; ++nt) *(f32x4*)(pH + nt * 16) = acc[nt];
}

__device__ __forceinline__ void m3_pass(const Args& A, int gw, int NGW, int lane) {
    const bf16* NUMI = (const bf16*)(A.ws + WS_NUMI); const bf16* INTER = (const bf16*)(A.ws + WS_INTER); const bf16* PROJ = (const bf16*)(A.ws + WS_PROJ); const bf16* QK = (const bf16*)(A.ws + WS_QK);
    const f32x4* MG = (const f32x4*)(A.ws + WS_MG); const f32x2* MPD = (const f32x2*)(A.ws + WS_MPD); const float* NALL = (const float*)(A.ws + WS_NALL); const float* DENI = (const float*)(A.ws + WS_DENI);
    bf16* MIX = (bf16*)(A.ws + WS_MIX); const float* mnorm = A.in[I_MNORM];
    for (int it = gw; it < MPR * 8; it += NGW) {
        const int row = it >> 3, h = it & 7, b = row >> 11, c = (row >> 6) & 31, unit = (b * 8 + h) * 32 + c, col = h * 512 + lane * 8;
        const v4u ni = *(const v4u*)(NUMI + (size_t)row * DM + col), iw = *(const v4u*)(INTER + (size_t)row * DM + col);
        const v4u ow = *(const v4u*)(PROJ + (size_t)row * NPROJ + 8192 + col), zw = *(const v4u*)(PROJ + (size_t)row * NPROJ + 12288 + col);
        const v2u qw = *(const v2u*)(QK + (size_t)row * DM + h * 512 + lane * 4); const f32x4 n4 = *(const f32x4*)(NALL + (size_t)unit * 256 + lane * 4);
        const f32x4 mg = MG[(size_t)row * 8 + h]; const float mp = MPD[unit][0]; const float deni = DENI[(size_t)row * 8 + h];
        const f32x4 mn0 = *(const f32x4*)(mnorm + col), mn1 = *(const f32x4*)(mnorm + col + 4);
        const float mm = fmaxf(mp, mg[2]), a = __expf(mp - mm), ex = __expf(-mm - mg[0]);
        const float qn = wave_sum((bflo(qw.x) * n4[0] + bfhi(qw.x) * n4[1]) + (bflo(qw.y) * n4[2] + bfhi(qw.y) * n4[3]));
        const float dn = fmaxf(fabsf(deni + a * qn), ex), rdn = 1.f / dn;
        const float nv[8] = {bflo(ni.x), bfhi(ni.x), bflo(ni.y), bfhi(ni.y), bflo(ni.z), bfhi(ni.z), bflo(ni.w), bfhi(ni.w)};
        const float iv[8] = {bflo(iw.x), bfhi(iw.x), bflo(iw.y), bfhi(iw.y), bflo(iw.z), bfhi(iw.z), bflo(iw.w), bfhi(iw.w)};
        const float ov[8] = {bflo(ow.x), bfhi(ow.x), bflo(ow.y), bfhi(ow.y), bflo(ow.z), bfhi(ow.z), bflo(ow.w), bfhi(ow.w)};
        const float zv[8] = {bflo(zw.x), bfhi(zw.x), bflo(zw.y), bfhi(zw.y), bflo(zw.z), bfhi(zw.z), bflo(zw.w), bfhi(zw.w)};
        const float mn[8] = {mn0[0], mn0[1], mn0[2], mn0[3], mn1[0], mn1[1], mn1[2], mn1[3]};
        float pre[8], ss = 0.f;
#pragma unroll
        for (int e = 0; e < 8; ++e) { pre[e] = (nv[e] + a * iv[e]) * rdn * sigm(ov[e]); ss += pre[e] * pre[e]; }
        const float rstd = rsqrtf(wave_sum(ss) * (1.f / 512.f) + EPS);
        float val[8];
#pragma unroll
        for (int e = 0; e < 8; ++e) val[e] = pre[e] * rstd * mn[e] * silu(zv[e]);
        v4u o; o.x = pk2(val[0], val[1]); o.y = pk2(val[2], val[3]); o.z = pk2(val[4], val[5]); o.w = pk2(val[6], val[7]);
        *(v4u*)(MIX + (size_t)row * 8192 + col) = o;
    }
}
__device__ __forceinline__ void s3_pass(const Args& A, int gw, int NGW, int lane) {
    const bf16* YI = (const bf16*)(A.ws + WS_YI); const bf16* YS = (const bf16*)(A.ws + WS_YS); const bf16* PROJ = (const bf16*)(A.ws + WS_PROJ); const bf16* XBC = (const bf16*)(A.ws + WS_XBC);
    const f32x2* SG = (const f32x2*)(A.ws + WS_SG); bf16* MIX = (bf16*)(A.ws + WS_MIX); const float* snorm = A.in[I_SNORM];
    for (int it = gw; it < MPR * 8; it += NGW) {
        const int row = it >> 3, g = it & 7, col = g * 512 + lane * 8, head = g * 8 + (lane >> 3);
        const v4u yi = *(const v4u*)(YI + (size_t)row * DM + col), ys = *(const v4u*)(YS + (size_t)row * DM + col);
        const v4u xw = *(const v4u*)(XBC + (size_t)row * 6144 + col), zw = *(const v4u*)(PROJ + (size_t)row * NPROJ + 16384 + col);
        const f32x2 sg = SG[(size_t)row * 64 + head]; const float eac = __expf(sg[1]), dsk = A.in[I_DSKIP][head];
        const f32x4 sn0 = *(const f32x4*)(snorm + col), sn1 = *(const f32x4*)(snorm + col + 4);
        const float a1[8] = {bflo(yi.x), bfhi(yi.x), bflo(yi.y), bfhi(yi.y), bflo(yi.z), bfhi(yi.z), bflo(yi.w), bfhi(yi.w)};
        const float a2[8] = {bflo(ys.x), bfhi(ys.x), bflo(ys.y), bfhi(ys.y), bflo(ys.z), bfhi(ys.z), bflo(ys.w), bfhi(ys.w)};
        const float xv[8] = {bflo(xw.x), bfhi(xw.x), bflo(xw.y), bfhi(xw.y), bflo(xw.z), bfhi(xw.z), bflo(xw.w), bfhi(xw.w)};
        const float zv[8] = {bflo(zw.x), bfhi(zw.x), bflo(zw.y), bfhi(zw.y), bflo(zw.z), bfhi(zw.z), bflo(zw.w), bfhi(zw.w)};
        const float sn[8] = {sn0[0], sn0[1], sn0[2], sn0[3], sn1[0], sn1[1], sn1[2], sn1[3]};
        float pre[8], ss = 0.f;
#pragma unroll
        for (int e = 0; e < 8; ++e) { pre[e] = (a1[e] + eac * a2[e] + dsk * xv[e]) * silu(zv[e]); ss += pre[e] * pre[e]; }
        const float rstd = rsqrtf(wave_sum(ss) * (1.f / 512.f) + EPS);
        v4u o; o.x = pk2(pre[0] * rstd * sn[0], pre[1] * rstd * sn[1]); o.y = pk2(pre[2] * rstd * sn[2], pre[3] * rstd * sn[3]); o.z = pk2(pre[4] * rstd * sn[4], pre[5] * rstd * sn[5]); o.w = pk2(pre[6] * rstd * sn[6], pre[7] * rstd * sn[7]);
        *(v4u*)(MIX + (size_t)row * 8192 + 4096 + col) = o;
    }
}


__device__ __forceinline__ void mlstm_sample_item(const Args& A, LAS unsigned char* lds, int item, int tid, int lane, int wave) {
    const int seq = item >> 3, h = item & 7;
    LAS float* qT = (LAS float*)lds; LAS float* kT = qT + 1024; LAS float* kwT = qT + 2048; LAS float* vS = qT + 3072; LAS float* n0S = qT + 5120; LAS float* gt = qT + 5376;
    LAS float* SSd = qT + 5408; LAS float* PSd = qT + 5440; LAS float* denS = qT + 5472; LAS float* wkS = qT + 5480; LAS float* ssS = qT + 5488; LAS float* accl = qT + 6144;
    const bf16* QK = (const bf16*)(A.ws + WS_QK); const bf16* PROJ = (const bf16*)(A.ws + WS_PROJ); const float* MG = (const float*)(A.ws + WS_MG);
    bf16* MIX = (bf16*)(A.ws + WS_MIX); const float* mnorm = A.in[I_MNORM];
    const int rowb = MPR + seq * 4;
    { const int idx = tid * 2, t = idx >> 8, d = idx & 255; const bf16* sp = QK + (size_t)(rowb + t) * DM + h * 512 + d;
      const unsigned qw = *(const unsigned*)sp, kw = *(const unsigned*)(sp + 256);
      qT[d * 4 + t] = bflo(qw); qT[(d + 1) * 4 + t] = bfhi(qw); kT[d * 4 + t] = bflo(kw); kT[(d + 1) * 4 + t] = bfhi(kw); }
    { const int idx = tid * 4, t = idx >> 9, v = idx & 511; const v2u vw = *(const v2u*)(PROJ + (size_t)(rowb + t) * NPROJ + 4096 + h * 512 + v);
      *(LAS f32x4*)(vS + t * 512 + v) = (f32x4){bflo(vw.x), bfhi(vw.x), bflo(vw.y), bfhi(vw.y)}; }
    if (tid < 256) n0S[tid] = A.in[I_MN][(size_t)(seq * 8 + h) * 256 + tid];
    if (tid < 16) { const int comp = tid >> 2, t = tid & 3; gt[comp * 4 + t] = MG[((size_t)(rowb + t) * 8 + h) * 4 + comp]; }
    __syncthreads();
    for (int pp = wave; pp < 20; pp += NWAVES) { float part = 0.f;
        if (pp < 16) { const int t = pp >> 2, s = pp & 3;
#pragma unroll
            for (int i = 0; i < 4; ++i) part += qT[(lane + 64 * i) * 4 + t] * kT[(lane + 64 * i) * 4 + s]; }
        else { const int t = pp - 16;
#pragma unroll
            for (int i = 0; i < 4; ++i) part += qT[(lane + 64 * i) * 4 + t] * n0S[lane + 64 * i]; }
        part = wave_sum(part); if (lane == 0) SSd[pp] = part; }
    __syncthreads();
    if (tid < 16) { const int t = tid >> 2, s = tid & 3; PSd[tid] = (s <= t) ? SSd[tid] * __expf(gt[t] + gt[4 + s]) : 0.f; }
    if (tid >= 64 && tid < 68) { const int s = tid - 64; wkS[s] = __expf(gt[3] + gt[4 + s]); }
    __syncthreads();
    if (tid < 4) denS[tid] = (PSd[tid * 4] + PSd[tid * 4 + 1]) + (PSd[tid * 4 + 2] + PSd[tid * 4 + 3]) + gt[8 + tid] * SSd[16 + tid];
    { const int i0 = tid * 2; kwT[i0] = kT[i0] * wkS[i0 & 3]; kwT[i0 + 1] = kT[i0 + 1] * wkS[(i0 + 1) & 3]; }
    __syncthreads();
    const float decay = gt[8 + 3];
    const int dr = tid >> 7, v4 = (tid & 127) * 4;
    f32x4 vv[4], acc[4];
#pragma unroll
    for (int s = 0; s < 4; ++s) { vv[s] = *(const LAS f32x4*)(vS + s * 512 + v4); acc[s] = (f32x4){0.f, 0.f, 0.f, 0.f}; }
    const float* C0 = A.in[I_MC] + (size_t)((seq * 8 + h) * 256) * 512 + v4; float* C1 = A.out + O_SC + (size_t)((seq * 8 + h) * 256) * 512 + v4;
#pragma unroll 8
    for (int i = 0; i < 64; ++i) { const int d = dr + 4 * i;
        const f32x4 c0 = __builtin_nontemporal_load((const f32x4*)(C0 + (size_t)d * 512));
        const f32x4 q4 = *(const LAS f32x4*)(qT + d * 4), kw4 = *(const LAS f32x4*)(kwT + d * 4);
#pragma unroll
        for (int t = 0; t < 4; ++t) acc[t] += q4[t] * c0;
        const f32x4 cn = decay * c0 + kw4[0] * vv[0] + kw4[1] * vv[1] + kw4[2] * vv[2] + kw4[3] * vv[3];
        __builtin_nontemporal_store(cn, (f32x4*)(C1 + (size_t)d * 512)); }
#pragma unroll
    for (int t = 0; t < 4; ++t) *(LAS f32x4*)(accl + (dr * 4 + t) * 512 + v4) = acc[t];
    __syncthreads();
    float val[4];
    { const int t = dr; f32x4 a = (f32x4){0.f, 0.f, 0.f, 0.f};
#pragma unroll
      for (int r = 0; r < 4; ++r) a += *(const LAS f32x4*)(accl + (r * 4 + t) * 512 + v4);
      f32x4 num = gt[8 + t] * a;
#pragma unroll
      for (int s = 0; s < 4; ++s) num += PSd[t * 4 + s] * vv[s];
      const float dn = fmaxf(fabsf(denS[t]), gt[12 + t]); const int row = rowb + t, col = h * 512 + v4;
      const v2u ow = *(const v2u*)(PROJ + (size_t)row * NPROJ + 8192 + col), zw = *(const v2u*)(PROJ + (size_t)row * NPROJ + 12288 + col);
      const f32x4 o4 = (f32x4){bflo(ow.x), bfhi(ow.x), bflo(ow.y), bfhi(ow.y)}, z4 = (f32x4){bflo(zw.x), bfhi(zw.x), bflo(zw.y), bfhi(zw.y)}; const f32x4 mn = *(const f32x4*)(mnorm + col);
      f32x4 pre; float ss = 0.f;
#pragma unroll
      for (int e = 0; e < 4; ++e) { pre[e] = (num[e] / dn) * sigm(o4[e]); ss += pre[e] * pre[e]; val[e] = pre[e] * mn[e] * silu(z4[e]); }
      ss = wave_sum(ss); if (lane == 0) ssS[wave] = ss; }
    __syncthreads();
    { const float rstd = rsqrtf((ssS[2 * dr] + ssS[2 * dr + 1]) * (1.f / 512.f) + EPS);
      v2u w; w.x = pk2(val[0] * rstd, val[1] * rstd); w.y = pk2(val[2] * rstd, val[3] * rstd); *(v2u*)(MIX + (size_t)(rowb + dr) * 8192 + h * 512 + v4) = w; }
    if (tid < 256) { const f32x4 kw = *(const LAS f32x4*)(kwT + tid * 4); A.out[O_SN + (size_t)(seq * 8 + h) * 256 + tid] = decay * n0S[tid] + ((kw[0] + kw[1]) + (kw[2] + kw[3])); }
    __syncthreads();
}

__device__ __forceinline__ void ssd_sample_item(const Args& A, LAS unsigned char* lds, int item, int tid, int lane, int wave) {
    const int seq = item >> 3, gi = item & 7, hd = gi * 8 + wave;
    LAS float* Cf = (LAS float*)lds; LAS float* Bf = Cf + 512; LAS float* xf = Cf + 1024; LAS float* dtS = Cf + 3072; LAS float* acS = Cf + 3104; LAS float* CBs = Cf + 3136;
    LAS float* xw = Cf + 3200; LAS float* yp = Cf + 5248; LAS float* ssS = Cf + 7296;
    const bf16* XBC = (const bf16*)(A.ws + WS_XBC); const bf16* PROJ = (const bf16*)(A.ws + WS_PROJ); const f32x2* SG = (const f32x2*)(A.ws + WS_SG);
    bf16* MIX = (bf16*)(A.ws + WS_MIX); const float* snorm = A.in[I_SNORM];
    const int rowb = MPR + seq * 4;
    { const int t = tid >> 7, n = tid & 127; const bf16* sp = XBC + (size_t)(rowb + t) * 6144 + 4096 + gi * 128 + n; Bf[t * 128 + n] = bf2f(sp[0]); Cf[t * 128 + n] = bf2f(sp[1024]); }
    { const int idx = tid * 4, t = idx >> 9, cidx = idx & 511; const v2u xv = *(const v2u*)(XBC + (size_t)(rowb + t) * 6144 + gi * 512 + cidx);
      *(LAS f32x4*)(xf + t * 512 + cidx) = (f32x4){bflo(xv.x), bfhi(xv.x), bflo(xv.y), bfhi(xv.y)}; }
    if (tid < 32) { const int hh = tid >> 2, t = tid & 3; const f32x2 sg = SG[(size_t)(rowb + t) * 64 + gi * 8 + hh]; dtS[hh * 4 + t] = sg[0]; acS[hh * 4 + t] = sg[1]; }
    __syncthreads();
#pragma unroll
    for (int e = 0; e < 2; ++e) { const int pp = wave * 2 + e, t = pp >> 2, s = pp & 3;
        float part = Cf[t * 128 + lane] * Bf[s * 128 + lane] + Cf[t * 128 + 64 + lane] * Bf[s * 128 + 64 + lane];
        part = wave_sum(part); if (lane == 0) CBs[pp] = part; }
#pragma unroll
    for (int i = 0; i < 4; ++i) { const int idx = tid + NTHREADS * i, hh = idx >> 8, p = (idx >> 2) & 63, s = idx & 3;
        xw[idx] = xf[s * 512 + hh * 64 + p] * dtS[hh * 4 + s] * __expf(acS[hh * 4 + 3] - acS[hh * 4 + s]); }
    __syncthreads();
    { const int n4 = (lane & 31) * 4, half = lane >> 5; f32x4 c4[4], b4[4];
#pragma unroll
      for (int t = 0; t < 4; ++t) { c4[t] = *(const LAS f32x4*)(Cf + t * 128 + n4); b4[t] = *(const LAS f32x4*)(Bf + t * 128 + n4); }
      const float ea = __expf(acS[wave * 4 + 3]);
      const float* H0 = A.in[I_SSSM] + (size_t)((seq * 64 + hd) * 64) * 128 + n4; float* H1 = A.out + O_SSSM + (size_t)((seq * 64 + hd) * 64) * 128 + n4;
#pragma unroll 4
      for (int i = 0; i < 32; ++i) { const int p = half + 2 * i;
          const f32x4 h4 = __builtin_nontemporal_load((const f32x4*)(H0 + (size_t)p * 128));
          const f32x4 xw4 = *(const LAS f32x4*)(xw + (wave * 64 + p) * 4);
          const f32x4 hn = ea * h4 + xw4[0] * b4[0] + xw4[1] * b4[1] + xw4[2] * b4[2] + xw4[3] * b4[3];
          __builtin_nontemporal_store(hn, (f32x4*)(H1 + (size_t)p * 128));
          float part[4];
#pragma unroll
          for (int t = 0; t < 4; ++t) { part[t] = (c4[t][0] * h4[0] + c4[t][1] * h4[1]) + (c4[t][2] * h4[2] + c4[t][3] * h4[3]);
              part[t] += __shfl_xor(part[t], 1); part[t] += __shfl_xor(part[t], 2); part[t] += __shfl_xor(part[t], 4); part[t] += __shfl_xor(part[t], 8); part[t] += __shfl_xor(part[t], 16); }
          if ((lane & 31) == 0) {
#pragma unroll
              for (int t = 0; t < 4; ++t) yp[(wave * 4 + t) * 64 + p] = part[t]; } } }
    __syncthreads();
    { const int p = lane; const float dskip = A.in[I_DSKIP][hd]; float pre[4];
#pragma unroll
      for (int t = 0; t < 4; ++t) { float y = __expf(acS[wave * 4 + t]) * yp[(wave * 4 + t) * 64 + p];
#pragma unroll
          for (int s = 0; s < 4; ++s) if (s <= t) y += CBs[t * 4 + s] * __expf(acS[wave * 4 + t] - acS[wave * 4 + s]) * dtS[wave * 4 + s] * xf[s * 512 + wave * 64 + p];
          y += dskip * xf[t * 512 + wave * 64 + p];
          const int row = rowb + t, col = hd * 64 + p; const float z = bf2f(PROJ[(size_t)row * NPROJ + 16384 + col]); pre[t] = y * silu(z);
          const float ss = wave_sum(pre[t] * pre[t]); if (lane == 0) ssS[wave * 4 + t] = ss; }
      __syncthreads();
#pragma unroll
      for (int t = 0; t < 4; ++t) { float tot = 0.f;
#pragma unroll
          for (int w = 0; w < 8; ++w) tot += ssS[w * 4 + t];
          const float rstd = rsqrtf(tot * (1.f / 512.f) + EPS); const int col = hd * 64 + p;
          MIX[(size_t)(rowb + t) * 8192 + 4096 + col] = (bf16)f2bf(pre[t] * rstd * snorm[col]); } }
    __syncthreads();
}


__global__ void __launch_bounds__(NTHREADS, 2) mk_fwd(Args args) {
    extern __shared__ __attribute__((aligned(16))) unsigned char lds_raw[];
    LAS unsigned char* lds = (LAS unsigned char*)lds_raw;
    volatile LAS unsigned* MISC = (volatile LAS unsigned*)(lds + LDSCTL_OFF);
    const int tid = threadIdx.x, lane = tid & 63, wave = __builtin_amdgcn_readfirstlane(tid >> 6);
    const int G = gridDim.x, bid = blockIdx.x;
    const int gw = bid * NWAVES + wave, NGW = G * NWAVES, gt = bid * NTHREADS + tid, NGT = G * NTHREADS;
    unsigned char* ws = args.ws;
    unsigned* ctl = (unsigned*)(ws + WS_CTL);
    if (tid < 64) MISC[tid] = 0u;
    __syncthreads();
    XcdBarrier bar; bar.bar = ctl + CW_BAR; bar.x = 0; bar.st = nullptr;
    if (MK_N_LAUNCHES == 1) bar = xcd_barrier_post(ctl + CW_BAR, MISC + 8);
#define GRID_BAR() do { if (MK_N_LAUNCHES == 1) xcd_barrier(bar); } while (0)
    const int lo = args.ph_lo, hi = args.ph_hi;
#define IN(k) (lo <= (k) && (k) < hi)
#define BOTH(k) (IN(k) && IN((k) + 1))

    if (IN(0)) {
#pragma nounroll
        for (int rep = 0; rep < (PROBE_DUP == 0 ? 2 : 1); ++rep) p0_prologue(args, lds, gw, NGW, lane, wave);
        if (BOTH(0)) GRID_BAR(); }
    if (IN(1)) {
        pg8::Gemm g{(const bf16*)(ws + WS_XN), (const bf16*)(ws + WS_W1T), DM, DM, DM}; pg8::Order S; S.init(MTOK / 256, NW1 / 256, G, bid, 0, 0, PROBE_DUP == 1 ? 2 : 1);
        pg8::EpiProj E{(bf16*)(ws + WS_PROJ), (float*)(ws + WS_GATES)};
        pg8::gemm_phase<pg8::EpiProj, pg8::Order>(lds, g, S, E);
        if (BOTH(1)) GRID_BAR();
    }
    if (IN(2)) {
        const bf16* PROJ = (const bf16*)(ws + WS_PROJ);
#pragma nounroll
        for (int rep = 0; rep < (PROBE_DUP == 2 ? 2 : 1); ++rep) {
        gate_scans(args, gw, NGW, lane);
        conv_part<4096, 8, true>(PROJ, nullptr, args.in[I_MCW], args.in[I_MCB], (bf16*)(ws + WS_UC), args.out + O_PMCONV, gt, NGT);
        conv_part<4096, 4, false>(PROJ, args.in[I_MCONV], args.in[I_MCW], args.in[I_MCB], (bf16*)(ws + WS_UC), args.out + O_SMCONV, gt, NGT);
        conv_part<6144, 8, true>(PROJ + 20480, nullptr, args.in[I_SCW], args.in[I_SCB], (bf16*)(ws + WS_XBC), args.out + O_PSCONV, gt, NGT);
        conv_part<6144, 4, false>(PROJ + 20480, args.in[I_SCONV], args.in[I_SCW], args.in[I_SCB], (bf16*)(ws + WS_XBC), args.out + O_SSCONV, gt, NGT); }
        if (BOTH(2)) GRID_BAR();
    }
    if (IN(3)) {
        if (bid == 0 && wave == 0) mlstm_m_carry(args, lane);
        { pg8::Gemm g{(const bf16*)(ws + WS_UC), (const bf16*)(ws + WS_WQK), DM, 512, 512}; pg8::Order S; S.init(MTOK / 256, 16, G, bid, 1, 512, PROBE_DUP == 3 ? 2 : 1);
          pg8::EpiBf16 E{(bf16*)(ws + WS_QK), DM};
          pg8::gemm_phase<pg8::EpiBf16, pg8::Order>(lds, g, S, E); }
        { pg8::Gemm g{(const bf16*)(ws + WS_PB), (const bf16*)(ws + WS_WPT), 256, 256, 256}; pg8::Order S; S.init(MTOK / 256, 16, G, bid, 0, 0, PROBE_DUP == 3 ? 2 : 1);
          pg8::EpiBf16 E{(bf16*)(ws + WS_PPB), DM};
          pg8::gemm_phase<pg8::EpiBf16, pg8::Order>(lds, g, S, E); }
        if (BOTH(3)) GRID_BAR();
    }
    if (IN(4)) {
#pragma nounroll
        for (int rep = 0; rep < (PROBE_DUP == 40 ? 2 : 1); ++rep) for (int it = bid; it < 1024; it += G) m1_unit(args, lds, it, tid, lane, wave);
#pragma nounroll
        for (int rep = 0; rep < (PROBE_DUP == 41 ? 2 : 1); ++rep) for (int it = bid; it < 1024; it += G) s1_unit(args, lds, it, tid, lane, wave);
        if (BOTH(4)) GRID_BAR();
    }
    if (IN(5)) {
        if (bid >= G - 32) nscan_item(args, bid - (G - 32), tid);
#pragma nounroll
        for (int rep = 0; rep < (PROBE_DUP == 50 ? 2 : 1); ++rep)
        for (int it = bid; it < 256; it += G) { if (it < 128) m2_item(args, lds, it, tid, lane, wave); else s2_item(args, lds, it - 128, tid, lane, wave); }
#pragma nounroll
        for (int rep = 0; rep < (PROBE_DUP == 52 ? 2 : 1); ++rep) for (int it = bid; it < 1024; it += G) mlstm_sample_item(args, lds, it, tid, lane, wave);
#pragma nounroll
        for (int rep = 0; rep < (PROBE_DUP == 53 ? 2 : 1); ++rep) for (int it = bid; it < 1024; it += G) ssd_sample_item(args, lds, it, tid, lane, wave);
        if (BOTH(5)) GRID_BAR();
    }
    if (IN(6)) {
#pragma nounroll
        for (int rep = 0; rep < (PROBE_DUP == 6 ? 2 : 1); ++rep) { m3_pass(args, gw, NGW, lane); s3_pass(args, gw, NGW, lane); }
        if (BOTH(6)) GRID_BAR();
    }
    if (IN(7)) {
        pg8::Gemm g{(const bf16*)(ws + WS_MIX), (const bf16*)(ws + WS_W2T), 8192, 8192, 8192}; pg8::Order S; S.init(MTOK / 256, 16, G, bid, 0, 0, PROBE_DUP == 7 ? 2 : 1);
        pg8::EpiX1 E{args.in[I_XP], args.in[I_XS], args.in[I_PLENORM], (float*)(ws + WS_X1), (bf16*)(ws + WS_X1G), (float*)(ws + WS_RS1), PROBE_DUP == 7 ? 0.5f : 1.f};
        pg8::gemm_phase<pg8::EpiX1, pg8::Order>(lds, g, S, E);
        if (BOTH(7)) GRID_BAR();
    }
    if (IN(8)) {
        pg8::Gemm g{(const bf16*)(ws + WS_X1G), (const bf16*)(ws + WS_WGT), DM, DM, DM}; pg8::Order S; S.init(MTOK / 256, 16, G, bid, 0, 0, PROBE_DUP == 8 ? 2 : 1);
        pg8::EpiGate E{(const float*)(ws + WS_X1), (const bf16*)(ws + WS_PPB), (const float*)(ws + WS_RS1), args.out + O_Y, (float*)(ws + WS_RS2), PROBE_DUP == 8 ? 0.5f : 1.f};
        pg8::gemm_phase<pg8::EpiGate, pg8::Order>(lds, g, S, E);
        if (BOTH(8)) GRID_BAR();
    }
    if (IN(9)) {
        const float* RS2 = (const float*)(ws + WS_RS2); const float* fn = args.in[I_FNORM]; float* Y = args.out + O_Y;
        for (int i = gt; i < MTOK * 1024; i += NGT) { const int row = i >> 10, c4 = (i & 1023) * 4;
            const float rstd = rsqrtf(RS2[row] * (1.f / DM) + EPS);
            const f32x4 g4 = *(const f32x4*)(fn + c4); f32x4 v = *(f32x4*)(Y + (size_t)row * DM + c4);
            v = v * rstd * g4; *(f32x4*)(Y + (size_t)row * DM + c4) = v; }
    }
#undef IN
#undef BOTH
#undef GRID_BAR
}

extern "C" void kernel_launch(void* const* d_in, const int* in_sizes, int n_in, void* d_out, int out_size, void* d_ws, size_t ws_size, hipStream_t stream) {
    static int grid = 0;
    if (grid == 0) {
        if (n_in != N_IN || (size_t)out_size != O_END || ws_size < WS_END) { fprintf(stderr, "kernel_launch: unexpected sizes n_in %d out %d ws %zu\n", n_in, out_size, ws_size); grid = -1; return; }
        int dev = 0, cus = 0, per_cu = 0;
        if (hipGetDevice(&dev) != hipSuccess || hipDeviceGetAttribute(&cus, hipDeviceAttributeMultiprocessorCount, dev) != hipSuccess) { grid = -1; return; }
        if (hipFuncSetAttribute((const void*)mk_fwd, hipFuncAttributeMaxDynamicSharedMemorySize, LDS_BYTES) != hipSuccess) { fprintf(stderr, "kernel_launch: hipFuncSetAttribute failed\n"); grid = -1; return; }
        if (hipOccupancyMaxActiveBlocksPerMultiprocessor(&per_cu, (const void*)mk_fwd, NTHREADS, LDS_BYTES) != hipSuccess || per_cu < 1) { fprintf(stderr, "kernel_launch: occupancy query says %d\n", per_cu); }
        (void)hipGetLastError();
        grid = cus;
    }
    if (grid < 0) return;
    if (hipMemsetAsync((char*)d_ws + WS_CTL, 0, CTL_ZERO_BYTES, stream) != hipSuccess) return;
    Args a{};
    for (int i = 0; i < N_IN; ++i) a.in[i] = (const float*)d_in[i];
    a.out = (float*)d_out; a.ws = (unsigned char*)d_ws;
    constexpr int NPH = 10;
    if (MK_N_LAUNCHES == 1) { a.ph_lo = 0; a.ph_hi = NPH; hipLaunchKernelGGL(mk_fwd, dim3(grid), dim3(NTHREADS), LDS_BYTES, stream, a); }
    else for (int p = 0; p < NPH; ++p) { a.ph_lo = p; a.ph_hi = p + 1; hipLaunchKernelGGL(mk_fwd, dim3(grid), dim3(NTHREADS), LDS_BYTES, stream, a); }
}
```

Baseline: 3.987 ms.

## Pad GEMM operand leading dimensions and batch strided loads across several kernels

Adds padded leading dimensions (LDX, LDM, LDP, LDQ) for the GEMM operand buffers and rearranges workspace offsets to fit them, so power-of-two row strides stop causing channel and bank conflicts. It also batches strided global loads into register arrays in the weight transpose, the dt scan and the SSD sample state update, and changes thread-to-row mappings in the m1/s1 staging loads. A second GEMM pipeline variant is added behind a macro, but the original one stays the default. The cost is more workspace memory and more register pressure from the batched loads.

```diff
diff --git a/kernel.hip b/kernel.hip
--- a/kernel.hip
+++ b/kernel.hip
@@ -3,6 +3,9 @@
 
 #ifndef PROBE_DUP
 #define PROBE_DUP -1
+#endif
+#ifndef PG8_SP2
+#define PG8_SP2 true
 #endif
 #ifndef MK_N_LAUNCHES
 #define MK_N_LAUNCHES 1
@@ -20,6 +23,7 @@
 constexpr int NWAVES = 8, NTHREADS = 512;
 constexpr int MTOK = 8704, MPR = 8192, DM = 4096, SEQ = 2048;
 constexpr int NPROJ = 26624, NW1 = 26880, INCOLS = 26704;
+constexpr int LDX = 4160, LDM = 8256, LDP = 320, LDQ = 576;
 constexpr float EPS = 1e-6f;
 enum { I_XP = 0, I_XS, I_PP, I_PS, I_MC, I_MN, I_MM, I_MCONV, I_SSSM, I_SCONV, I_NORMIN, I_WIN, I_BIG, I_BFG, I_MCW, I_MCB, I_WQ, I_WK, I_MNORM,
        I_SCW, I_SCB, I_DTB, I_ALOG, I_DSKIP, I_SNORM, I_WOUT, I_PLEPROJ, I_PLEGATE, I_PLENORM, I_FNORM, N_IN };
@@ -28,10 +32,10 @@
 constexpr size_t MiB = 1u << 20;
 constexpr size_t WS_CTL = 0, CTL_ZERO_BYTES = 4 * MiB;
 constexpr size_t WS_NRM = 1 * MiB, WS_RS1 = 2 * MiB, WS_RS2 = 2 * MiB + 65536;
-constexpr size_t WS_W1T = 4 * MiB, WS_W2T = 214 * MiB, WS_WGT = 278 * MiB, WS_WPT = 310 * MiB, WS_WQK = 312 * MiB, WS_XN = 316 * MiB, WS_PB = 384 * MiB,
-                 WS_PROJ = 389 * MiB, WS_GATES = 831 * MiB, WS_UC = 840 * MiB, WS_QK = 908 * MiB, WS_XBC = 976 * MiB, WS_MG = 1078 * MiB, WS_SG = 1080 * MiB,
-                 WS_MIX = 1085 * MiB, WS_X1 = 1221 * MiB, WS_X1G = 1357 * MiB, WS_PPB = 1425 * MiB,
-                 WS_KWT = 1493 * MiB, WS_XWT = 1525 * MiB, WS_BMT = 1589 * MiB, WS_KWS = 1605 * MiB, WS_NALL = 1606 * MiB, WS_DENI = 1607 * MiB, WS_CS = 1608 * MiB, WS_MPD = 1609 * MiB, WS_END = 1610 * MiB;
+constexpr size_t WS_W1T = 4 * MiB, WS_W2T = 218 * MiB, WS_WGT = 283 * MiB, WS_WPT = 316 * MiB, WS_WQK = 319 * MiB, WS_XN = 324 * MiB, WS_PB = 394 * MiB,
+                 WS_PROJ = 400 * MiB, WS_GATES = 842 * MiB, WS_UC = 851 * MiB, WS_QK = 921 * MiB, WS_XBC = 989 * MiB, WS_MG = 1091 * MiB, WS_SG = 1093 * MiB,
+                 WS_MIX = 1098 * MiB, WS_X1 = 1236 * MiB, WS_X1G = 1372 * MiB, WS_PPB = 1442 * MiB,
+                 WS_KWT = 1510 * MiB, WS_XWT = 1542 * MiB, WS_BMT = 1606 * MiB, WS_KWS = 1622 * MiB, WS_NALL = 1623 * MiB, WS_DENI = 1624 * MiB, WS_CS = 1625 * MiB, WS_MPD = 1626 * MiB, WS_END = 1627 * MiB;
 constexpr size_t WS_NUMI = WS_UC, WS_INTER = WS_XN, WS_YI = WS_W1T, WS_YS = WS_W1T + 64 * MiB, WS_VT = WS_W1T + 128 * MiB;
 constexpr int CW_TMO = 0, CW_BAR = 4096;
 constexpr int LDSCTL_OFF = 131072, LDS_BYTES = 147456;
@@ -74,7 +78,7 @@
     __device__ __forceinline__ void done(const Unit&) const {}
 };
 
-template <class Epi, class Sched, bool ALIGN_EPI = true>
+template <class Epi, class Sched, bool ALIGN_EPI = true, bool SP2 = PG8_SP2>
 __device__ __forceinline__ void gemm_phase(LAS unsigned char* lds, const Gemm g, const Sched& S, const Epi& E) {
     const int tid = threadIdx.x, wid = __builtin_amdgcn_readfirstlane(tid >> 6), lane = tid & 63, wr = wid >> 2, wc = wid & 3, fr = lane & 15, fq = lane >> 4;
     const int K = g.K, nt = K / BK;
@@ -113,11 +117,19 @@
     bf16x8 At[4][2], B0[2][2], B1[2][2];
     const char* cA = (const char*)g.A + (size_t)cur.pm * tstepA + (size_t)S.a_koff(cur) * 2; const char* cB = (const char*)g.Bt + (size_t)cur.pn * tstepB;
     S.a_ready(cur);
+    if constexpr (SP2) {
     PG8_STAGE(PG8_SB(0, 0), cB, voffB); PG8_STAGE(PG8_SB(0, 1), cB + hstepB, voffB); PG8_STAGE(PG8_SA(0, 0), cA, voffA); PG8_STAGE(PG8_SA(0, 1), cA + hstepA, voffA);
     if (wr == 1) PG8_BAR;
     PG8_WAIT_V(2); PG8_BAR;
     PG8_STAGE(PG8_SB(1, 0), cB + kstep, voffB); PG8_STAGE(PG8_SA(1, 0), cA + kstep, voffA); PG8_STAGE(PG8_SB(1, 1), cB + hstepB + kstep, voffB);
     PG8_WAIT_V(6); PG8_BAR;
+    } else {
+    PG8_STAGE(PG8_SB(0, 0), cB, voffB); PG8_STAGE(PG8_SA(0, 0), cA, voffA); PG8_STAGE(PG8_SB(0, 1), cB + hstepB, voffB); PG8_STAGE(PG8_SA(0, 1), cA + hstepA, voffA);
+    if (wr == 1) PG8_BAR;
+    PG8_WAIT_V(4); PG8_BAR;
+    PG8_STAGE(PG8_SB(1, 0), cB + kstep, voffB); PG8_STAGE(PG8_SA(1, 0), cA + kstep, voffA); PG8_STAGE(PG8_SB(1, 1), cB + hstepB + kstep, voffB);
+    PG8_WAIT_V(6); PG8_BAR;
+    }
     for (;;) {
         const bool has_next = S.next(ui + 1, nxt);
         const char* nA = has_next ? (const char*)g.A + (size_t)nxt.pm * tstepA + (size_t)S.a_koff(nxt) * 2 : cA; const char* nB = has_next ? (const char*)g.Bt + (size_t)nxt.pn * tstepB : cB;
@@ -127,6 +139,7 @@
             const char* a2 = last ? nA : cA + (size_t)(t + 2) * kstep; const char* b2 = last ? nB : cB + (size_t)(t + 2) * kstep;
             const char* a3 = a2 + kstep; const char* b3 = b2 + kstep;
             if (last && has_next) S.a_ready(nxt);
+            if constexpr (SP2) {
             PG8_LDB(B0, 0, 0); PG8_LDB(B1, 0, 1); PG8_SCHED; PG8_LDA(At, 0, 0); PG8_STAGE(PG8_SA(1, 1), a1 + hstepA, voffA);
             PG8_WAIT_V(8); PG8_WAIT_L(0); PG8_BAR; PG8_MMA(0, 0, At, B0); PG8_MMA(0, 1, At, B1); PG8_BAR; PG8_SCHED;
             PG8_LDA(At, 0, 1); PG8_STAGE(PG8_SB(0, 0), b2, voffB); PG8_STAGE(PG8_SB(0, 1), b2 + hstepB, voffB); PG8_STAGE(PG8_SA(0, 0), a2, voffA);
@@ -135,6 +148,24 @@
             PG8_WAIT_V(8); PG8_WAIT_L(0); PG8_BAR; PG8_MMA(0, 0, At, B0); PG8_MMA(0, 1, At, B1); PG8_BAR; PG8_SCHED;
             PG8_LDA(At, 1, 1); PG8_STAGE(PG8_SB(1, 0), b3, voffB); PG8_STAGE(PG8_SB(1, 1), b3 + hstepB, voffB); PG8_STAGE(PG8_SA(1, 0), a3, voffA);
             PG8_WAIT_V(8); PG8_WAIT_L(0); PG8_BAR; PG8_MMA(1, 0, At, B0); PG8_MMA(1, 1, At, B1); PG8_BAR; PG8_SCHED;
+            } else {
+            PG8_LDB(B0, 0, 0); PG8_SCHED; PG8_LDA(At, 0, 0); PG8_STAGE(PG8_SA(1, 1), a1 + hstepA, voffA);
+            PG8_WAIT_L(8); PG8_BAR; PG8_WAIT_L(0); PG8_MMA(0, 0, At, B0); PG8_BAR; PG8_SCHED;
+            PG8_LDB(B1, 0, 1); PG8_STAGE(PG8_SB(0, 0), b2, voffB);
+            PG8_BAR; PG8_WAIT_L(0); PG8_MMA(0, 1, At, B1); PG8_BAR;
+            PG8_LDA(At, 0, 1); PG8_STAGE(PG8_SA(0, 0), a2, voffA);
+            PG8_BAR; PG8_WAIT_L(0); PG8_MMA(1, 0, At, B0); PG8_BAR; PG8_SCHED;
+            PG8_STAGE(PG8_SB(0, 1), b2 + hstepB, voffB);
+            PG8_WAIT_V(6); PG8_BAR; PG8_MMA(1, 1, At, B1); PG8_BAR;
+            PG8_LDB(B0, 1, 0); PG8_SCHED; PG8_LDA(At, 1, 0); PG8_STAGE(PG8_SA(0, 1), a2 + hstepA, voffA);
+            PG8_WAIT_L(8); PG8_BAR; PG8_WAIT_L(0); PG8_MMA(0, 0, At, B0); PG8_BAR; PG8_SCHED;
+            PG8_LDB(B1, 1, 1); PG8_STAGE(PG8_SB(1, 0), b3, voffB);
+            PG8_BAR; PG8_WAIT_L(0); PG8_MMA(0, 1, At, B1); PG8_BAR;
+            PG8_LDA(At, 1, 1); PG8_STAGE(PG8_SA(1, 0), a3, voffA);
+            PG8_BAR; PG8_WAIT_L(0); PG8_MMA(1, 0, At, B0); PG8_BAR; PG8_SCHED;
+            PG8_STAGE(PG8_SB(1, 1), b3 + hstepB, voffB);
+            PG8_WAIT_V(6); PG8_BAR; PG8_MMA(1, 1, At, B1); PG8_BAR;
+            }
         }
         if constexpr (ALIGN_EPI) { if (wr == 0) PG8_BAR; }
         E(acc, cur, wr, wc, fr, fq); S.done(cur);
@@ -224,7 +255,7 @@
                     for (int n = 0; n < 2; ++n) { const int co = bj * HALF + n * 16; const f32x4 v = *(const f32x4*)(xrow + co) + acc[ai][bj][m][n];
                         *(f32x4*)(X1 + off + co) = v; ss += (v[0] * v[0] + v[1] * v[1]) + (v[2] * v[2] + v[3] * v[3]);
                         const f32x4 gv = *(const f32x4*)(gn + col0 + co); v2u w; w.x = pk2(v[0] * gv[0], v[1] * gv[1]); w.y = pk2(v[2] * gv[2], v[3] * gv[3]);
-                        *(v2u*)(X1G + off + co) = w; }
+                        *(v2u*)(X1G + (size_t)row * LDX + col0 + co) = w; }
                 ss += __shfl_xor(ss, 16); ss += __shfl_xor(ss, 32);
                 if (fq == 0) atomicAdd(RS + row, ss * ssw); }
     }
@@ -331,9 +362,12 @@
 template <bool MAP>
 __device__ __forceinline__ void transpose_item(const float* W, int ldw, bf16* WT, int ldt, int k0, int n0, LAS float* scr, int lane, float scale) {
     const int nn = n0 + (lane & 31); const int oc = MAP ? w1_colmap(nn) : nn;
-    const float* src = W + (size_t)k0 * ldw + (oc >= 0 ? oc : 0);
-#pragma unroll 8
-    for (int i = 0; i < 32; ++i) { const int kk = 2 * i + (lane >> 5); const float v = src[(size_t)kk * ldw]; scr[kk * 33 + (lane & 31)] = (oc >= 0) ? v * scale : 0.f; }
+    const int loff = (lane >> 5) * ldw + (oc >= 0 ? oc : 0);
+    float tv[32];
+#pragma unroll
+    for (int i = 0; i < 32; ++i) { const float* rowp = W + (size_t)(k0 + 2 * i) * ldw; tv[i] = rowp[loff]; }
+#pragma unroll
+    for (int i = 0; i < 32; ++i) { const int kk = 2 * i + (lane >> 5); scr[kk * 33 + (lane & 31)] = (oc >= 0) ? tv[i] * scale : 0.f; }
     LDS_WAIT(); asm volatile("" ::: "memory");
     const int c = lane & 7;
 #pragma unroll
@@ -348,13 +382,13 @@
     constexpr int I1 = 64 * 840, I2 = 128 * 128, I3 = 64 * 128, I4 = 4 * 128, I5 = 1024;
     for (int it = gw; it < I1 + I2 + I3 + I4 + I5; it += NGW) {
         int r = it;
-        if (r < I1) { transpose_item<true>(A.in[I_WIN], INCOLS, (bf16*)(ws + WS_W1T), DM, (r / 840) * 64, (r % 840) * 32, scr, lane, 1.f); continue; } r -= I1;
-        if (r < I2) { transpose_item<false>(A.in[I_WOUT], DM, (bf16*)(ws + WS_W2T), 8192, (r / 128) * 64, (r % 128) * 32, scr, lane, 1.f); continue; } r -= I2;
-        if (r < I3) { transpose_item<false>(A.in[I_PLEGATE], DM, (bf16*)(ws + WS_WGT), DM, (r / 128) * 64, (r % 128) * 32, scr, lane, 1.f); continue; } r -= I3;
-        if (r < I4) { transpose_item<false>(A.in[I_PLEPROJ], DM, (bf16*)(ws + WS_WPT), 256, (r / 128) * 64, (r % 128) * 32, scr, lane, 1.f); continue; } r -= I4;
+        if (r < I1) { transpose_item<true>(A.in[I_WIN], INCOLS, (bf16*)(ws + WS_W1T), LDX, (r / 840) * 64, (r % 840) * 32, scr, lane, 1.f); continue; } r -= I1;
+        if (r < I2) { transpose_item<false>(A.in[I_WOUT], DM, (bf16*)(ws + WS_W2T), LDM, (r / 128) * 64, (r % 128) * 32, scr, lane, 1.f); continue; } r -= I2;
+        if (r < I3) { transpose_item<false>(A.in[I_PLEGATE], DM, (bf16*)(ws + WS_WGT), LDX, (r / 128) * 64, (r % 128) * 32, scr, lane, 1.f); continue; } r -= I3;
+        if (r < I4) { transpose_item<false>(A.in[I_PLEPROJ], DM, (bf16*)(ws + WS_WPT), LDP, (r / 128) * 64, (r % 128) * 32, scr, lane, 1.f); continue; } r -= I4;
         { const int hw = r >> 6, h = hw >> 1, which = hw & 1, q = r & 63;
           const float* W = (which ? A.in[I_WK] : A.in[I_WQ]) + (size_t)h * 512 * 256;
-          transpose_item<false>(W, 256, (bf16*)(ws + WS_WQK) + (size_t)(h * 512 + which * 256) * 512, 512, (q >> 3) * 64, (q & 7) * 32, scr, lane, which ? 0.0625f : 1.f); }
+          transpose_item<false>(W, 256, (bf16*)(ws + WS_WQK) + (size_t)(h * 512 + which * 256) * LDQ, LDQ, (q >> 3) * 64, (q & 7) * 32, scr, lane, which ? 0.0625f : 1.f); }
     }
     const float* gn = A.in[I_NORMIN];
     for (int m = gw; m < MTOK; m += NGW) {
@@ -363,7 +397,7 @@
 #pragma unroll
         for (int j = 0; j < 16; ++j) { v[j] = ((const f32x4*)xrow)[lane + 64 * j]; s += (v[j][0] * v[j][0] + v[j][1] * v[j][1]) + (v[j][2] * v[j][2] + v[j][3] * v[j][3]); }
         const float rstd = rsqrtf(wave_sum(s) * (1.f / DM) + EPS);
-        bf16* orow = (bf16*)(ws + WS_XN) + (size_t)m * DM;
+        bf16* orow = (bf16*)(ws + WS_XN) + (size_t)m * LDX;
 #pragma unroll
         for (int j = 0; j < 16; ++j) { const f32x4 g4 = ((const f32x4*)gn)[lane + 64 * j]; v2u w; w.x = pk2(v[j][0] * rstd * g4[0], v[j][1] * rstd * g4[1]); w.y = pk2(v[j][2] * rstd * g4[2], v[j][3] * rstd * g4[3]);
             ((v2u*)orow)[lane + 64 * j] = w; }
@@ -373,11 +407,11 @@
           const float* src = (row < MPR ? A.in[I_PP] + (size_t)row * 256 : A.in[I_PS] + (size_t)(row - MPR) * 256) + c8;
           const f32x4 a = *(const f32x4*)src, b = *(const f32x4*)(src + 4);
           v4u w; w.x = pk2(a[0], a[1]); w.y = pk2(a[2], a[3]); w.z = pk2(b[0], b[1]); w.w = pk2(b[2], b[3]);
-          *(v4u*)((bf16*)(ws + WS_PB) + (size_t)row * 256 + c8) = w; } }
+          *(v4u*)((bf16*)(ws + WS_PB) + (size_t)row * LDP + c8) = w; } }
 }
 
 template <int NCH, int NT, bool PROMPT>
-__device__ __forceinline__ void conv_part(const bf16* src  , const float* state_in, const float* w, const float* bias, bf16* dst, float* out_state, int gt, int NGT) {
+__device__ __forceinline__ void conv_part(const bf16* src  , const float* state_in, const float* w, const float* bias, bf16* dst, int dst_ld, float* out_state, int gt, int NGT) {
     constexpr int CG = NCH / 8, NBLK = PROMPT ? SEQ / NT : 1, NSEQ = PROMPT ? 4 : 128;
     for (int it = gt; it < NSEQ * NBLK * CG; it += NGT) {
         const int cg = it % CG, q = it / CG, seq = q / NBLK, blk = q % NBLK, c0 = cg * 8;
@@ -411,7 +445,7 @@
 #pragma unroll
             for (int e = 0; e < 8; ++e) { y[e] = silu(bv[e] + wv[0][e] * win[0][e] + wv[1][e] * win[1][e] + wv[2][e] * win[2][e] + wv[3][e] * cur[e]); win[0][e] = win[1][e]; win[1][e] = win[2][e]; win[2][e] = cur[e]; }
             v4u o; o.x = pk2(y[0], y[1]); o.y = pk2(y[2], y[3]); o.z = pk2(y[4], y[5]); o.w = pk2(y[6], y[7]);
-            *(v4u*)(dst + (size_t)(row0 + i) * NCH + c0) = o;
+            *(v4u*)(dst + (size_t)(row0 + i) * dst_ld + c0) = o;
         }
         if (!PROMPT || blk == NBLK - 1) { float* op = out_state + (size_t)seq * 3 * NCH + c0;
 #pragma unroll
@@ -453,8 +487,11 @@
         } else if (it < 384) {
             const int q = it - 256, seq = q >> 5, c = q & 31, hd = lane, rowb = seq * SEQ + c * 64;
             const float dtb = A.in[I_DTB][hd], Aneg = -__expf(A.in[I_ALOG][hd]); float ac = 0.f;
-#pragma unroll 8
-            for (int t = 0; t < 64; ++t) { const float dt = softplus(GT[(size_t)(rowb + t) * 256 + 16 + hd] + dtb); ac += dt * Aneg; SG[(size_t)(rowb + t) * 64 + hd] = (f32x2){dt, ac}; }
+            float gv[64];
+#pragma unroll
+            for (int t = 0; t < 64; ++t) { const float* rp = GT + (size_t)(rowb + t) * 256 + 16; gv[t] = rp[hd]; }
+#pragma unroll
+            for (int t = 0; t < 64; ++t) { const float dt = softplus(gv[t] + dtb); ac += dt * Aneg; SG[(size_t)(rowb + t) * 64 + hd] = (f32x2){dt, ac}; }
         } else {
             const int seq = it - 384, hd = lane; const float dtb = A.in[I_DTB][hd], Aneg = -__expf(A.in[I_ALOG][hd]); float ac = 0.f;
 #pragma unroll
@@ -487,11 +524,11 @@
     for (int i = 0; i < 4; ++i) { const int piece = tid + NTHREADS * i, r = piece >> 5, cc = piece & 31;
         const bf16* sp = QK + (size_t)(row0 + r) * DM + h * 512 + cc * 8;
         const v4u q = *(const v4u*)sp, k = *(const v4u*)(sp + 256);
-        const bf16* vp = PROJ + (size_t)(row0 + r) * NPROJ + 4096 + h * 512 + cc * 8;
-        vr0[i] = *(const v4u*)vp; vr1[i] = *(const v4u*)(vp + 256);
+        { const int rv = piece & 63, cv = piece >> 6; const bf16* vp = PROJ + (size_t)(row0 + rv) * NPROJ + 4096 + h * 512 + cv * 8;
+          vr0[i] = *(const v4u*)vp; vr1[i] = *(const v4u*)(vp + 256); }
         *(LAS v4u*)(Qs + r * 264 + cc * 8) = q; *(LAS v4u*)(Ks + r * 264 + cc * 8) = k; }
     if (tid < 64) { const f32x4 mg = MG[(size_t)(row0 + tid) * 8 + h]; const float mp = MPD[unit][0]; aS[tid] = -fmaxf(mp, mg[2]); gS[tid] = mg[1]; }
-#define M1_VT_WRITE(vr) do { _Pragma("unroll") for (int i = 0; i < 4; ++i) { const int piece = tid + NTHREADS * i, r = piece >> 5, cc = piece & 31; const unsigned w_[4] = {vr[i].x, vr[i].y, vr[i].z, vr[i].w}; \
+#define M1_VT_WRITE(vr) do { _Pragma("unroll") for (int i = 0; i < 4; ++i) { const int piece = tid + NTHREADS * i, r = piece & 63, cc = piece >> 6; const unsigned w_[4] = {vr[i].x, vr[i].y, vr[i].z, vr[i].w}; \
         _Pragma("unroll") for (int e = 0; e < 4; ++e) { Vt[(cc * 8 + 2 * e) * 72 + r] = (bf16)(w_[e] & 0xffffu); Vt[(cc * 8 + 2 * e + 1) * 72 + r] = (bf16)(w_[e] >> 16); } } } while (0)
     M1_VT_WRITE(vr0);
     __syncthreads();
@@ -553,7 +590,7 @@
     bf16* YI = (bf16*)(A.ws + WS_YI); bf16* BMT = (bf16*)(A.ws + WS_BMT) + (size_t)unit * 8192; bf16* XWT = (bf16*)(A.ws + WS_XWT);
     const int l4 = lane >> 4, l15 = lane & 15;
 #pragma unroll
-    for (int i = 0; i < 2; ++i) { const int piece = tid + NTHREADS * i, r = piece >> 4, cc = piece & 15;
+    for (int i = 0; i < 2; ++i) { const int piece = tid + NTHREADS * i, r = piece & 63, cc = piece >> 6;
         const bf16* sp = XBC + (size_t)(row0 + r) * 6144 + 4096 + g * 128 + cc * 8;
         const v4u bm = *(const v4u*)sp, cm = *(const v4u*)(sp + 1024);
         *(LAS v4u*)(Cs + r * 136 + cc * 8) = cm; *(LAS v4u*)(Bs + r * 136 + cc * 8) = bm;
@@ -561,7 +598,7 @@
 #pragma unroll
         for (int e = 0; e < 4; ++e) { Bt[(cc * 8 + 2 * e) * 72 + r] = (bf16)(w[e] & 0xffffu); Bt[(cc * 8 + 2 * e + 1) * 72 + r] = (bf16)(w[e] >> 16); } }
 #pragma unroll
-    for (int i = 0; i < 8; ++i) { const int piece = tid + NTHREADS * i, r = piece >> 6, cc = piece & 63;
+    for (int i = 0; i < 8; ++i) { const int piece = tid + NTHREADS * i, r = piece & 63, cc = piece >> 6;
         const v4u xv = *(const v4u*)(XBC + (size_t)(row0 + r) * 6144 + g * 512 + cc * 8); const unsigned w[4] = {xv.x, xv.y, xv.z, xv.w};
 #pragma unroll
         for (int e = 0; e < 4; ++e) { Xt[(cc * 8 + 2 * e) * 72 + r] = (bf16)(w[e] & 0xffffu); Xt[(cc * 8 + 2 * e + 1) * 72 + r] = (bf16)(w[e] >> 16); } }
@@ -747,7 +784,7 @@
 #pragma unroll
         for (int e = 0; e < 8; ++e) val[e] = pre[e] * rstd * mn[e] * silu(zv[e]);
         v4u o; o.x = pk2(val[0], val[1]); o.y = pk2(val[2], val[3]); o.z = pk2(val[4], val[5]); o.w = pk2(val[6], val[7]);
-        *(v4u*)(MIX + (size_t)row * 8192 + col) = o;
+        *(v4u*)(MIX + (size_t)row * LDM + col) = o;
     }
 }
 __device__ __forceinline__ void s3_pass(const Args& A, int gw, int NGW, int lane) {
@@ -769,7 +806,7 @@
         for (int e = 0; e < 8; ++e) { pre[e] = (a1[e] + eac * a2[e] + dsk * xv[e]) * silu(zv[e]); ss += pre[e] * pre[e]; }
         const float rstd = rsqrtf(wave_sum(ss) * (1.f / 512.f) + EPS);
         v4u o; o.x = pk2(pre[0] * rstd * sn[0], pre[1] * rstd * sn[1]); o.y = pk2(pre[2] * rstd * sn[2], pre[3] * rstd * sn[3]); o.z = pk2(pre[4] * rstd * sn[4], pre[5] * rstd * sn[5]); o.w = pk2(pre[6] * rstd * sn[6], pre[7] * rstd * sn[7]);
-        *(v4u*)(MIX + (size_t)row * 8192 + 4096 + col) = o;
+        *(v4u*)(MIX + (size_t)row * LDM + 4096 + col) = o;
     }
 }
 
@@ -805,19 +842,26 @@
     { const int i0 = tid * 2; kwT[i0] = kT[i0] * wkS[i0 & 3]; kwT[i0 + 1] = kT[i0 + 1] * wkS[(i0 + 1) & 3]; }
     __syncthreads();
     const float decay = gt[8 + 3];
-    const int dr = tid >> 7, v4 = (tid & 127) * 4;
+    const int dr = wave >> 1, v4 = (tid & 127) * 4;
     f32x4 vv[4], acc[4];
 #pragma unroll
     for (int s = 0; s < 4; ++s) { vv[s] = *(const LAS f32x4*)(vS + s * 512 + v4); acc[s] = (f32x4){0.f, 0.f, 0.f, 0.f}; }
-    const float* C0 = A.in[I_MC] + (size_t)((seq * 8 + h) * 256) * 512 + v4; float* C1 = A.out + O_SC + (size_t)((seq * 8 + h) * 256) * 512 + v4;
-#pragma unroll 8
-    for (int i = 0; i < 64; ++i) { const int d = dr + 4 * i;
-        const f32x4 c0 = __builtin_nontemporal_load((const f32x4*)(C0 + (size_t)d * 512));
-        const f32x4 q4 = *(const LAS f32x4*)(qT + d * 4), kw4 = *(const LAS f32x4*)(kwT + d * 4);
-#pragma unroll
-        for (int t = 0; t < 4; ++t) acc[t] += q4[t] * c0;
-        const f32x4 cn = decay * c0 + kw4[0] * vv[0] + kw4[1] * vv[1] + kw4[2] * vv[2] + kw4[3] * vv[3];
-        __builtin_nontemporal_store(cn, (f32x4*)(C1 + (size_t)d * 512)); }
+    const float* C0 = A.in[I_MC] + (size_t)((seq * 8 + h) * 256 + dr) * 512; float* C1 = A.out + O_SC + (size_t)((seq * 8 + h) * 256 + dr) * 512;
+    f32x4 cbuf[2][8];
+#pragma unroll
+    for (int r = 0; r < 8; ++r) { const float* rp = C0 + (size_t)(4 * r) * 512; cbuf[0][r] = __builtin_nontemporal_load((const f32x4*)(rp + v4)); }
+#pragma unroll
+    for (int bt = 0; bt < 8; ++bt) {
+        if (bt < 7) {
+#pragma unroll
+            for (int r = 0; r < 8; ++r) { const float* rp = C0 + (size_t)(4 * ((bt + 1) * 8 + r)) * 512; cbuf[(bt + 1) & 1][r] = __builtin_nontemporal_load((const f32x4*)(rp + v4)); } }
+#pragma unroll
+        for (int r = 0; r < 8; ++r) { const int d = dr + 4 * (bt * 8 + r); const f32x4 c0 = cbuf[bt & 1][r];
+            const f32x4 q4 = *(const LAS f32x4*)(qT + d * 4), kw4 = *(const LAS f32x4*)(kwT + d * 4);
+#pragma unroll
+            for (int t = 0; t < 4; ++t) acc[t] += q4[t] * c0;
+            const f32x4 cn = decay * c0 + kw4[0] * vv[0] + kw4[1] * vv[1] + kw4[2] * vv[2] + kw4[3] * vv[3];
+            { float* wp = C1 + (size_t)(4 * (bt * 8 + r)) * 512; __builtin_nontemporal_store(cn, (f32x4*)(wp + v4)); } } }
 #pragma unroll
     for (int t = 0; t < 4; ++t) *(LAS f32x4*)(accl + (dr * 4 + t) * 512 + v4) = acc[t];
     __syncthreads();
@@ -837,7 +881,7 @@
       ss = wave_sum(ss); if (lane == 0) ssS[wave] = ss; }
     __syncthreads();
     { const float rstd = rsqrtf((ssS[2 * dr] + ssS[2 * dr + 1]) * (1.f / 512.f) + EPS);
-      v2u w; w.x = pk2(val[0] * rstd, val[1] * rstd); w.y = pk2(val[2] * rstd, val[3] * rstd); *(v2u*)(MIX + (size_t)(rowb + dr) * 8192 + h * 512 + v4) = w; }
+      v2u w; w.x = pk2(val[0] * rstd, val[1] * rstd); w.y = pk2(val[2] * rstd, val[3] * rstd); *(v2u*)(MIX + (size_t)(rowb + dr) * LDM + h * 512 + v4) = w; }
     if (tid < 256) { const f32x4 kw = *(const LAS f32x4*)(kwT + tid * 4); A.out[O_SN + (size_t)(seq * 8 + h) * 256 + tid] = decay * n0S[tid] + ((kw[0] + kw[1]) + (kw[2] + kw[3])); }
     __syncthreads();
 }
@@ -866,20 +910,27 @@
 #pragma unroll
       for (int t = 0; t < 4; ++t) { c4[t] = *(const LAS f32x4*)(Cf + t * 128 + n4); b4[t] = *(const LAS f32x4*)(Bf + t * 128 + n4); }
       const float ea = __expf(acS[wave * 4 + 3]);
-      const float* H0 = A.in[I_SSSM] + (size_t)((seq * 64 + hd) * 64) * 128 + n4; float* H1 = A.out + O_SSSM + (size_t)((seq * 64 + hd) * 64) * 128 + n4;
-#pragma unroll 4
-      for (int i = 0; i < 32; ++i) { const int p = half + 2 * i;
-          const f32x4 h4 = __builtin_nontemporal_load((const f32x4*)(H0 + (size_t)p * 128));
-          const f32x4 xw4 = *(const LAS f32x4*)(xw + (wave * 64 + p) * 4);
-          const f32x4 hn = ea * h4 + xw4[0] * b4[0] + xw4[1] * b4[1] + xw4[2] * b4[2] + xw4[3] * b4[3];
-          __builtin_nontemporal_store(hn, (f32x4*)(H1 + (size_t)p * 128));
-          float part[4];
-#pragma unroll
-          for (int t = 0; t < 4; ++t) { part[t] = (c4[t][0] * h4[0] + c4[t][1] * h4[1]) + (c4[t][2] * h4[2] + c4[t][3] * h4[3]);
-              part[t] += __shfl_xor(part[t], 1); part[t] += __shfl_xor(part[t], 2); part[t] += __shfl_xor(part[t], 4); part[t] += __shfl_xor(part[t], 8); part[t] += __shfl_xor(part[t], 16); }
-          if ((lane & 31) == 0) {
-#pragma unroll
-              for (int t = 0; t < 4; ++t) yp[(wave * 4 + t) * 64 + p] = part[t]; } } }
+      const float* H0 = A.in[I_SSSM] + (size_t)((seq * 64 + hd) * 64) * 128; float* H1 = A.out + O_SSSM + (size_t)((seq * 64 + hd) * 64) * 128; const int hoff = half * 128 + n4;
+      f32x4 hbuf[2][8];
+#pragma unroll
+      for (int r = 0; r < 8; ++r) { const float* rp = H0 + (size_t)(2 * r) * 128; hbuf[0][r] = __builtin_nontemporal_load((const f32x4*)(rp + hoff)); }
+#pragma unroll
+      for (int bt = 0; bt < 4; ++bt) {
+          if (bt < 3) {
+#pragma unroll
+              for (int r = 0; r < 8; ++r) { const float* rp = H0 + (size_t)(2 * ((bt + 1) * 8 + r)) * 128; hbuf[(bt + 1) & 1][r] = __builtin_nontemporal_load((const f32x4*)(rp + hoff)); } }
+#pragma unroll
+          for (int r = 0; r < 8; ++r) { const int p = half + 2 * (bt * 8 + r); const f32x4 h4 = hbuf[bt & 1][r];
+              const f32x4 xw4 = *(const LAS f32x4*)(xw + (wave * 64 + p) * 4);
+              const f32x4 hn = ea * h4 + xw4[0] * b4[0] + xw4[1] * b4[1] + xw4[2] * b4[2] + xw4[3] * b4[3];
+              { float* wp = H1 + (size_t)(2 * (bt * 8 + r)) * 128; __builtin_nontemporal_store(hn, (f32x4*)(wp + hoff)); }
+              float part[4];
+#pragma unroll
+              for (int t = 0; t < 4; ++t) { part[t] = (c4[t][0] * h4[0] + c4[t][1] * h4[1]) + (c4[t][2] * h4[2] + c4[t][3] * h4[3]);
+                  part[t] += __shfl_xor(part[t], 1); part[t] += __shfl_xor(part[t], 2); part[t] += __shfl_xor(part[t], 4); part[t] += __shfl_xor(part[t], 8); part[t] += __shfl_xor(part[t], 16); }
+              if ((lane & 31) == 0) {
+#pragma unroll
+                  for (int t = 0; t < 4; ++t) yp[(wave * 4 + t) * 64 + p] = part[t]; } } } }
     __syncthreads();
     { const int p = lane; const float dskip = A.in[I_DSKIP][hd]; float pre[4];
 #pragma unroll
@@ -895,7 +946,7 @@
 #pragma unroll
           for (int w = 0; w < 8; ++w) tot += ssS[w * 4 + t];
           const float rstd = rsqrtf(tot * (1.f / 512.f) + EPS); const int col = hd * 64 + p;
-          MIX[(size_t)(rowb + t) * 8192 + 4096 + col] = (bf16)f2bf(pre[t] * rstd * snorm[col]); } }
+          MIX[(size_t)(rowb + t) * LDM + 4096 + col] = (bf16)f2bf(pre[t] * rstd * snorm[col]); } }
     __syncthreads();
 }
 
@@ -923,7 +974,7 @@
         for (int rep = 0; rep < (PROBE_DUP == 0 ? 2 : 1); ++rep) p0_prologue(args, lds, gw, NGW, lane, wave);
         if (BOTH(0)) GRID_BAR(); }
     if (IN(1)) {
-        pg8::Gemm g{(const bf16*)(ws + WS_XN), (const bf16*)(ws + WS_W1T), DM, DM, DM}; pg8::Order S; S.init(MTOK / 256, NW1 / 256, G, bid, 0, 0, PROBE_DUP == 1 ? 2 : 1);
+        pg8::Gemm g{(const bf16*)(ws + WS_XN), (const bf16*)(ws + WS_W1T), LDX, LDX, DM}; pg8::Order S; S.init(MTOK / 256, NW1 / 256, G, bid, 0, 0, PROBE_DUP == 1 ? 2 : 1);
         pg8::EpiProj E{(bf16*)(ws + WS_PROJ), (float*)(ws + WS_GATES)};
         pg8::gemm_phase<pg8::EpiProj, pg8::Order>(lds, g, S, E);
         if (BOTH(1)) GRID_BAR();
@@ -933,18 +984,18 @@
 #pragma nounroll
         for (int rep = 0; rep < (PROBE_DUP == 2 ? 2 : 1); ++rep) {
         gate_scans(args, gw, NGW, lane);
-        conv_part<4096, 8, true>(PROJ, nullptr, args.in[I_MCW], args.in[I_MCB], (bf16*)(ws + WS_UC), args.out + O_PMCONV, gt, NGT);
-        conv_part<4096, 4, false>(PROJ, args.in[I_MCONV], args.in[I_MCW], args.in[I_MCB], (bf16*)(ws + WS_UC), args.out + O_SMCONV, gt, NGT);
-        conv_part<6144, 8, true>(PROJ + 20480, nullptr, args.in[I_SCW], args.in[I_SCB], (bf16*)(ws + WS_XBC), args.out + O_PSCONV, gt, NGT);
-        conv_part<6144, 4, false>(PROJ + 20480, args.in[I_SCONV], args.in[I_SCW], args.in[I_SCB], (bf16*)(ws + WS_XBC), args.out + O_SSCONV, gt, NGT); }
+        conv_part<4096, 8, true>(PROJ, nullptr, args.in[I_MCW], args.in[I_MCB], (bf16*)(ws + WS_UC), LDX, args.out + O_PMCONV, gt, NGT);
+        conv_part<4096, 4, false>(PROJ, args.in[I_MCONV], args.in[I_MCW], args.in[I_MCB], (bf16*)(ws + WS_UC), LDX, args.out + O_SMCONV, gt, NGT);
+        conv_part<6144, 8, true>(PROJ + 20480, nullptr, args.in[I_SCW], args.in[I_SCB], (bf16*)(ws + WS_XBC), 6144, args.out + O_PSCONV, gt, NGT);
+        conv_part<6144, 4, false>(PROJ + 20480, args.in[I_SCONV], args.in[I_SCW], args.in[I_SCB], (bf16*)(ws + WS_XBC), 6144, args.out + O_SSCONV, gt, NGT); }
         if (BOTH(2)) GRID_BAR();
     }
     if (IN(3)) {
         if (bid == 0 && wave == 0) mlstm_m_carry(args, lane);
-        { pg8::Gemm g{(const bf16*)(ws + WS_UC), (const bf16*)(ws + WS_WQK), DM, 512, 512}; pg8::Order S; S.init(MTOK / 256, 16, G, bid, 1, 512, PROBE_DUP == 3 ? 2 : 1);
+        { pg8::Gemm g{(const bf16*)(ws + WS_UC), (const bf16*)(ws + WS_WQK), LDX, LDQ, 512}; pg8::Order S; S.init(MTOK / 256, 16, G, bid, 1, 512, PROBE_DUP == 3 ? 2 : 1);
           pg8::EpiBf16 E{(bf16*)(ws + WS_QK), DM};
           pg8::gemm_phase<pg8::EpiBf16, pg8::Order>(lds, g, S, E); }
-        { pg8::Gemm g{(const bf16*)(ws + WS_PB), (const bf16*)(ws + WS_WPT), 256, 256, 256}; pg8::Order S; S.init(MTOK / 256, 16, G, bid, 0, 0, PROBE_DUP == 3 ? 2 : 1);
+        { pg8::Gemm g{(const bf16*)(ws + WS_PB), (const bf16*)(ws + WS_WPT), LDP, LDP, 256}; pg8::Order S; S.init(MTOK / 256, 16, G, bid, 0, 0, PROBE_DUP == 3 ? 2 : 1);
           pg8::EpiBf16 E{(bf16*)(ws + WS_PPB), DM};
           pg8::gemm_phase<pg8::EpiBf16, pg8::Order>(lds, g, S, E); }
         if (BOTH(3)) GRID_BAR();
@@ -973,13 +1024,13 @@
         if (BOTH(6)) GRID_BAR();
     }
     if (IN(7)) {
-        pg8::Gemm g{(const bf16*)(ws + WS_MIX), (const bf16*)(ws + WS_W2T), 8192, 8192, 8192}; pg8::Order S; S.init(MTOK / 256, 16, G, bid, 0, 0, PROBE_DUP == 7 ? 2 : 1);
+        pg8::Gemm g{(const bf16*)(ws + WS_MIX), (const bf16*)(ws + WS_W2T), LDM, LDM, 8192}; pg8::Order S; S.init(MTOK / 256, 16, G, bid, 0, 0, PROBE_DUP == 7 ? 2 : 1);
         pg8::EpiX1 E{args.in[I_XP], args.in[I_XS], args.in[I_PLENORM], (float*)(ws + WS_X1), (bf16*)(ws + WS_X1G), (float*)(ws + WS_RS1), PROBE_DUP == 7 ? 0.5f : 1.f};
         pg8::gemm_phase<pg8::EpiX1, pg8::Order>(lds, g, S, E);
         if (BOTH(7)) GRID_BAR();
     }
     if (IN(8)) {
-        pg8::Gemm g{(const bf16*)(ws + WS_X1G), (const bf16*)(ws + WS_WGT), DM, DM, DM}; pg8::Order S; S.init(MTOK / 256, 16, G, bid, 0, 0, PROBE_DUP == 8 ? 2 : 1);
+        pg8::Gemm g{(const bf16*)(ws + WS_X1G), (const bf16*)(ws + WS_WGT), LDX, LDX, DM}; pg8::Order S; S.init(MTOK / 256, 16, G, bid, 0, 0, PROBE_DUP == 8 ? 2 : 1);
         pg8::EpiGate E{(const float*)(ws + WS_X1), (const bf16*)(ws + WS_PPB), (const float*)(ws + WS_RS1), args.out + O_Y, (float*)(ws + WS_RS2), PROBE_DUP == 8 ? 0.5f : 1.f};
         pg8::gemm_phase<pg8::EpiGate, pg8::Order>(lds, g, S, E);
         if (BOTH(8)) GRID_BAR();
```

Result: faster. 3.885 ms (-2.6%).
